# Kernel tuning notes

Hardware: AMD Instinct MI355X
Metric: run time of the kernel (lower is better)

## Reference

```python
"""Hybrid bidirectional encoder trunk (DEPTH layers), applied with shared weights to two request groups.

Per layer (pre-RMSNorm everywhere, plain residual adds):
  h = x + 1/2 * SwiGLU_1(rms(x))                       (macaron half-step FFN)
  u = rms(h) @ W_in                                    (one combined input projection, columns partitioned)
  mix = concat[ MLA(u_mla) , HGRN2_bidir(u_hgrn) ]     (parallel head groups, 512 + 512 = 1024 wide)
  h = h + mix @ W_o                                    (one output projection)
  h = h + 1/2 * SwiGLU_2(rms(h))                       (macaron half-step FFN)
  h = h + sigmoid(rms(h) @ W_pg) * (p[l] @ W_pp)       (per-layer input embedding)
final RMSNorm.

Inputs:  x_prompt (BATCH, SEQ, D_MODEL), x_sample (DEC_BATCH, DEC_SEQ, D_MODEL),
         p_prompt (DEPTH, BATCH, SEQ, 256), p_sample (DEPTH, DEC_BATCH, DEC_SEQ, 256), weights.
Outputs: (y_prompt (BATCH, SEQ, D_MODEL), y_sample (DEC_BATCH, DEC_SEQ, D_MODEL)).
"""
import math
import jax, jax.numpy as jnp
from jax import lax

D_MODEL = 1024
BATCH = 2
SEQ = 16384
DEPTH = 1
DEC_BATCH = 16
DEC_SEQ = 4096

PLE_DIM = 256
D_FF = 2816
EPS = 1e-6
MLA_HEADS = 8
QK_NOPE = 64
QK_ROPE = 32
V_HEAD = 64
Q_LORA = 384
KV_LORA = 256
MLA_WIDTH = MLA_HEADS * V_HEAD
ROPE_BASE = 10000.0
Q_BLOCK = 128
HG_HEADS = 4
HG_DK = 128
HG_DV = 128
HG_KDIM = HG_HEADS * HG_DK
HG_WIDTH = HG_HEADS * HG_DV
CHUNK = 64
D_MIX = MLA_WIDTH + HG_WIDTH
IN_SIZES = (Q_LORA, KV_LORA, QK_ROPE, HG_KDIM, HG_WIDTH, HG_KDIM, HG_KDIM, HG_WIDTH)
D_IN = Q_LORA + KV_LORA + QK_ROPE + 3 * HG_KDIM + 2 * HG_WIDTH


def _rms(x, g):
    xf = x.astype(jnp.float32)
    y = xf * lax.rsqrt(jnp.mean(xf * xf, axis=-1, keepdims=True) + EPS)
    return y.astype(x.dtype) * g


def _swiglu(x, wg, wu, wd):
    return (jax.nn.silu(x @ wg) * (x @ wu)) @ wd


def _rope(x, cos, sin):
    x1, x2 = jnp.split(x, 2, axis=-1)
    return jnp.concatenate([x1 * cos - x2 * sin, x1 * sin + x2 * cos], axis=-1)


def _split_cols(u):
    out = []
    start = 0
    for n in IN_SIZES:
        out.append(u[..., start:start + n])
        start += n
    return out


def _mla(c_q, c_kv, k_r, q_norm, kv_norm, w_uq, w_uk, w_uv):
    """Bidirectional multi-head latent attention. c_q (B,S,Q_LORA), c_kv (B,S,KV_LORA), k_r (B,S,QK_ROPE)."""
    B, S, _ = c_q.shape
    q = (_rms(c_q, q_norm) @ w_uq).reshape(B, S, MLA_HEADS, QK_NOPE + QK_ROPE)
    q_nope, q_rope = q[..., :QK_NOPE], q[..., QK_NOPE:]
    ckv = _rms(c_kv, kv_norm)
    k_nope = (ckv @ w_uk).reshape(B, S, MLA_HEADS, QK_NOPE)
    v = (ckv @ w_uv).reshape(B, S, MLA_HEADS, V_HEAD)
    inv_freq = jnp.exp(jnp.arange(0, QK_ROPE, 2, dtype=jnp.float32) * (-math.log(ROPE_BASE) / QK_ROPE))
    ang = jnp.arange(S, dtype=jnp.float32)[:, None] * inv_freq[None, :]
    cos = jnp.cos(ang).astype(c_q.dtype)
    sin = jnp.sin(ang).astype(c_q.dtype)
    q_rope = _rope(q_rope, cos[:, None, :], sin[:, None, :])
    k_r = _rope(k_r, cos, sin)
    nb = S // Q_BLOCK
    qn = q_nope.reshape(B, nb, Q_BLOCK, MLA_HEADS, QK_NOPE).transpose(1, 0, 2, 3, 4)
    qr = q_rope.reshape(B, nb, Q_BLOCK, MLA_HEADS, QK_ROPE).transpose(1, 0, 2, 3, 4)
    scale = (QK_NOPE + QK_ROPE) ** -0.5

    def block(args):
        qn_b, qr_b = args
        s = (jnp.einsum('bqhd,bkhd->bhqk', qn_b, k_nope)
             + jnp.einsum('bqhr,bkr->bhqk', qr_b, k_r))
        pr = jax.nn.softmax(s.astype(jnp.float32) * scale, axis=-1).astype(v.dtype)
        return jnp.einsum('bhqk,bkhd->bqhd', pr, v)

    o = lax.map(block, (qn, qr))
    return o.transpose(1, 0, 2, 3, 4).reshape(B, S, MLA_WIDTH)


def _hgrn_chunk_scan(q, k, v, logf):
    """S_t = diag(f_t) S_{t-1} + k_t v_t^T, o_t = S_t^T q_t, chunkwise. q,k,logf (B,H,S,DK); v (B,H,S,DV)."""
    B, H, S, dk = q.shape
    dv = v.shape[-1]
    n = S // CHUNK

    def chunks(t):
        return t.reshape(B, H, n, CHUNK, t.shape[-1]).transpose(2, 0, 1, 3, 4)

    lower = jnp.tril(jnp.ones((CHUNK, CHUNK), dtype=bool))[:, :, None]

    def step(state, inp):
        qc, kc, vc, gc = inp
        b = jnp.cumsum(gc, axis=2)
        o_inter = jnp.einsum('bhtk,bhkv->bhtv', qc * jnp.exp(b), state)
        diff = b[:, :, :, None, :] - b[:, :, None, :, :]
        dec = jnp.exp(jnp.where(lower, diff, -jnp.inf))
        a = jnp.einsum('bhtsk,bhsk->bhts', qc[:, :, :, None, :] * dec, kc)
        o = o_inter + jnp.einsum('bhts,bhsv->bhtv', a, vc)
        b_last = b[:, :, -1:, :]
        state = (jnp.exp(b_last[:, :, 0, :])[..., None] * state
                 + jnp.einsum('bhsk,bhsv->bhkv', kc * jnp.exp(b_last - b), vc))
        return state, o

    state0 = jnp.zeros((B, H, dk, dv), jnp.float32)
    _, o = lax.scan(step, state0, (chunks(q), chunks(k), chunks(v), chunks(logf)))
    return o.transpose(1, 2, 0, 3, 4).reshape(B, H, S, dv)


def _hgrn(h_q, h_i, h_ff, h_fb, h_g, lb_f, lb_b, o_norm):
    """Bidirectional HGRN2 head group; returns (B,S,HG_WIDTH)."""
    B, S, _ = h_q.shape

    def heads(t):
        return t.astype(jnp.float32).reshape(B, S, HG_HEADS, -1).transpose(0, 2, 1, 3)

    q = heads(jax.nn.silu(h_q))
    v = heads(h_i)

    def decay(h_f, lb):
        z = h_f.astype(jnp.float32)
        lb = lb.astype(jnp.float32)
        f = lb + (1.0 - lb) * jax.nn.sigmoid(z)
        return heads((1.0 - lb) * jax.nn.sigmoid(-z)), heads(jnp.log(f))

    k_f, g_f = decay(h_ff, lb_f)
    k_b, g_b = decay(h_fb, lb_b)
    o_fwd = _hgrn_chunk_scan(q, k_f, v, g_f)
    o_bwd = jnp.flip(_hgrn_chunk_scan(jnp.flip(q, axis=2), jnp.flip(k_b, axis=2),
                                      jnp.flip(v, axis=2), jnp.flip(g_b, axis=2)), axis=2)
    o = o_fwd + o_bwd
    o = (o * lax.rsqrt(jnp.mean(o * o, axis=-1, keepdims=True) + EPS)
         * o_norm.astype(jnp.float32).reshape(HG_HEADS, 1, HG_DV))
    o = o.transpose(0, 2, 1, 3).reshape(B, S, HG_WIDTH).astype(h_q.dtype)
    return o * jax.nn.silu(h_g)


def _trunk(x, p, ffn1_norm, ffn1_wg, ffn1_wu, ffn1_wd, mix_norm, w_in, q_norm, w_uq,
           kv_norm, w_uk, w_uv, hg_lb, hg_norm, w_o, ffn2_norm, ffn2_wg, ffn2_wu, ffn2_wd,
           ple_norm, w_ple_gate, w_ple_proj, final_norm):
    lb = jnp.cumsum(jax.nn.softmax(hg_lb.astype(jnp.float32), axis=1), axis=1)
    h = x
    for l in range(DEPTH):
        h = h + 0.5 * _swiglu(_rms(h, ffn1_norm[l]), ffn1_wg[l], ffn1_wu[l], ffn1_wd[l])
        u = _rms(h, mix_norm[l]) @ w_in[l]
        c_q, c_kv, k_r, h_q, h_i, h_ff, h_fb, h_g = _split_cols(u)
        mix = jnp.concatenate([
            _mla(c_q, c_kv, k_r, q_norm[l], kv_norm[l], w_uq[l], w_uk[l], w_uv[l]),
            _hgrn(h_q, h_i, h_ff, h_fb, h_g, lb[0, l], lb[1, l], hg_norm[l]),
        ], axis=-1)
        h = h + mix @ w_o[l]
        h = h + 0.5 * _swiglu(_rms(h, ffn2_norm[l]), ffn2_wg[l], ffn2_wu[l], ffn2_wd[l])
        gate = jax.nn.sigmoid(_rms(h, ple_norm[l]) @ w_ple_gate[l])
        h = h + gate * (p[l].astype(h.dtype) @ w_ple_proj[l])
    return _rms(h, final_norm)


def setup_inputs(seed: int = 0) -> dict:
    key = jax.random.key(seed)
    ks = jax.random.split(key, 32)
    f32 = jnp.float32

    def nrm(k, shape, fan_in):
        return jax.random.normal(k, shape, f32) * (fan_in ** -0.5)

    def gain(k, shape):
        return 1.0 + 0.05 * jax.random.normal(k, shape, f32)

    L = DEPTH
    return {
        "x_prompt": jax.random.normal(ks[0], (BATCH, SEQ, D_MODEL), f32),
        "x_sample": jax.random.normal(ks[1], (DEC_BATCH, DEC_SEQ, D_MODEL), f32),
        "p_prompt": jax.random.normal(ks[2], (DEPTH, BATCH, SEQ, PLE_DIM), f32),
        "p_sample": jax.random.normal(ks[3], (DEPTH, DEC_BATCH, DEC_SEQ, PLE_DIM), f32),
        "ffn1_norm": gain(ks[4], (L, D_MODEL)),
        "ffn1_wg": nrm(ks[5], (L, D_MODEL, D_FF), D_MODEL),
        "ffn1_wu": nrm(ks[6], (L, D_MODEL, D_FF), D_MODEL),
        "ffn1_wd": nrm(ks[7], (L, D_FF, D_MODEL), D_FF),
        "mix_norm": gain(ks[8], (L, D_MODEL)),
        "w_in": nrm(ks[9], (L, D_MODEL, D_IN), D_MODEL),
        "q_norm": gain(ks[10], (L, Q_LORA)),
        "w_uq": nrm(ks[11], (L, Q_LORA, MLA_HEADS * (QK_NOPE + QK_ROPE)), Q_LORA),
        "kv_norm": gain(ks[12], (L, KV_LORA)),
        "w_uk": nrm(ks[13], (L, KV_LORA, MLA_HEADS * QK_NOPE), KV_LORA),
        "w_uv": nrm(ks[14], (L, KV_LORA, MLA_HEADS * V_HEAD), KV_LORA),
        "hg_lb": 0.5 * jax.random.normal(ks[15], (2, L + 1, HG_KDIM), f32),
        "hg_norm": gain(ks[16], (L, HG_WIDTH)),
        "w_o": nrm(ks[17], (L, D_MIX, D_MODEL), D_MIX),
        "ffn2_norm": gain(ks[18], (L, D_MODEL)),
        "ffn2_wg": nrm(ks[19], (L, D_MODEL, D_FF), D_MODEL),
        "ffn2_wu": nrm(ks[20], (L, D_MODEL, D_FF), D_MODEL),
        "ffn2_wd": nrm(ks[21], (L, D_FF, D_MODEL), D_FF),
        "ple_norm": gain(ks[22], (L, D_MODEL)),
        "w_ple_gate": nrm(ks[23], (L, D_MODEL, D_MODEL), D_MODEL),
        "w_ple_proj": nrm(ks[24], (L, PLE_DIM, D_MODEL), PLE_DIM),
        "final_norm": gain(ks[25], (D_MODEL,)),
    }


def reference(x_prompt, x_sample, p_prompt, p_sample, ffn1_norm, ffn1_wg, ffn1_wu, ffn1_wd,
              mix_norm, w_in, q_norm, w_uq, kv_norm, w_uk, w_uv, hg_lb, hg_norm, w_o,
              ffn2_norm, ffn2_wg, ffn2_wu, ffn2_wd, ple_norm, w_ple_gate, w_ple_proj, final_norm):
    w = (ffn1_norm, ffn1_wg, ffn1_wu, ffn1_wd, mix_norm, w_in, q_norm, w_uq, kv_norm, w_uk, w_uv,
         hg_lb, hg_norm, w_o, ffn2_norm, ffn2_wg, ffn2_wu, ffn2_wd, ple_norm, w_ple_gate,
         w_ple_proj, final_norm)
    y_prompt = _trunk(x_prompt, p_prompt, *w)
    y_sample = _trunk(x_sample, p_sample, *w)
    return (y_prompt, y_sample)
```

## Files before the change

kernel.hip:

```cpp
#include <hip/hip_runtime.h>
#include <hip/hip_cooperative_groups.h>
#include <cstdio>
#include <cstdint>
namespace cg = cooperative_groups;

constexpr int DM = 1024, T_P = 32768, T_ALL = 98304, S_P = 16384, S_S = 4096;
constexpr int DFF = 2816, NGU = 5632, NIN = 3328, NMLA = 768, NHG = 2560, PLE = 256;
constexpr float EPS = 1e-6f;
__device__ __forceinline__ int row_pos(int row) { return row < T_P ? (row & (S_P - 1)) : (row & (S_S - 1)); }

namespace pg8 {
#define PG8_LAS __attribute__((address_space(3)))
typedef unsigned short bf16_t;
typedef short bf16x8 __attribute__((ext_vector_type(8)));
typedef float f32x4 __attribute__((ext_vector_type(4)));
typedef unsigned u32x4 __attribute__((ext_vector_type(4)));
constexpr int BM = 256, BK = 64, HALF = 128, HTB = HALF * BK * 2  , STAGE_BYTES = 8 * HTB, NXCD = 8, WGM = 8;

__host__ __device__ __forceinline__ int lds_byte(int r, int c) { const int st = (r >> 4) * 2 + (c >> 5), rr = r & 15, cc = c & 31, ob = rr * 64 + cc * 2; return st * 1024 + (ob ^ (((ob >> 9) & 1) << 5)); }
__host__ __device__ __forceinline__ void stage_rc(int b, int& R, int& C) { const int st = b / 1024, sb = b % 1024, swz = sb ^ (((sb >> 9) & 1) << 5); R = (st >> 1) * 16 + swz / 64; C = (st & 1) * 32 + (swz % 64) / 2; }
__host__ __device__ __forceinline__ int perm32(int rho) { const int n = rho >> 4, i = rho & 15; return 8 * (i >> 2) + 4 * n + (i & 3); }

struct Unit { int pm, pn; };
struct Gemm { const bf16_t* A; const bf16_t* Bt; int M, N, K, lda, ldb; };

struct StaticOrder {
    int nM, nN, nwg, G, c;
    __host__ __device__ void init(int M, int N, int G_, int c_) { nM = M / BM; nN = N / BM; nwg = nM * nN; G = G_; c = c_; }
    __host__ __device__ bool next(int i, Unit& u) const {
        const long L = (long)i * G + c; if (L >= nwg) return false;
        int wgid = (int)L; { const int q = nwg / NXCD, r = nwg % NXCD, xcd = wgid % NXCD, off = wgid / NXCD; wgid = (xcd < r ? xcd * (q + 1) : r * (q + 1) + (xcd - r) * q) + off; }
        const int nig = WGM * nN, gid = wgid / nig, fm = gid * WGM, gsz = (nM - fm) < WGM ? (nM - fm) : WGM;
        u.pm = fm + ((wgid % nig) % gsz); u.pn = (wgid % nig) / gsz; return true;
    }
    __device__ __forceinline__ void a_ready(const Unit&) const {}
    __device__ __forceinline__ void done(const Unit&) const {}
};
__device__ __forceinline__ unsigned cvt_pk_bf16(float lo, float hi) { unsigned r; asm volatile("v_cvt_pk_bf16_f32 %0, %1, %2" : "=v"(r) : "v"(lo), "v"(hi)); return r; }
typedef unsigned u32x2 __attribute__((ext_vector_type(2)));
__device__ __forceinline__ float bf2f(unsigned short h) { return __uint_as_float(((unsigned)h) << 16); }
__device__ __forceinline__ float fsigmoid(float x) { return __builtin_amdgcn_rcpf(1.0f + __expf(-x)); }
__device__ __forceinline__ float row_sum4(float s) { s += __shfl_xor(s, 16); s += __shfl_xor(s, 32); return s; }

struct EpiSwiGLU {
    static constexpr bool PERM = true, AFTER_DRAIN = false;
    bf16_t* O; const float* ss;
    __device__ __forceinline__ void operator()(const f32x4 (&acc)[2][2][4][2], const Unit& u, int wr, int wc, int fr, int fq) const {
        const int row0 = u.pm * BM + wr * 64 + fr; const int col0 = u.pn * HALF + wc * 32 + 8 * fq;
#pragma unroll
        for (int ai = 0; ai < 2; ++ai)
#pragma unroll
            for (int m = 0; m < 4; ++m) { const int row = row0 + ai * HALF + m * 16; const float r = rsqrtf(ss[row] * (1.0f / 1024.0f) + 1e-6f);
                float v[8];
#pragma unroll
                for (int n = 0; n < 2; ++n)
#pragma unroll
                    for (int j = 0; j < 4; ++j) { const float g = acc[ai][0][m][n][j] * r, uu = acc[ai][1][m][n][j] * r; v[n * 4 + j] = g * fsigmoid(g) * uu; }
                u32x4 w; w.x = cvt_pk_bf16(v[0], v[1]); w.y = cvt_pk_bf16(v[2], v[3]); w.z = cvt_pk_bf16(v[4], v[5]); w.w = cvt_pk_bf16(v[6], v[7]);
                *(u32x4*)(O + (size_t)row * 2816 + col0) = w; }
    }
};
template <int MODE> struct EpiRes {
    static constexpr bool PERM = true, AFTER_DRAIN = false;
    const float* xp; const float* xs; bf16_t* hb; bf16_t* hout; float* ssout; const float* ssin; const bf16_t* proj;
    __device__ __forceinline__ void operator()(const f32x4 (&acc)[2][2][4][2], const Unit& u, int wr, int wc, int fr, int fq) const {
        const int row0 = u.pm * BM + wr * 64 + fr; const int col0 = u.pn * BM + wc * 32 + 8 * fq;
#pragma unroll
        for (int ai = 0; ai < 2; ++ai)
#pragma unroll
            for (int m = 0; m < 4; ++m) { const int row = row0 + ai * HALF + m * 16; float sq = 0.f; float r3 = 0.f;
                if (MODE == 3) r3 = rsqrtf(ssin[row] * (1.0f / 1024.0f) + 1e-6f);
#pragma unroll
                for (int bj = 0; bj < 2; ++bj) { const size_t off = (size_t)row * 1024 + col0 + bj * HALF; float b[8], v[8];
                    if (MODE == 0) { const float* xr = (row < 32768) ? (xp + off) : (xs + (off - (size_t)32768 * 1024)); const f32x4 b0 = *(const f32x4*)xr, b1 = *(const f32x4*)(xr + 4);
                        b[0] = b0[0]; b[1] = b0[1]; b[2] = b0[2]; b[3] = b0[3]; b[4] = b1[0]; b[5] = b1[1]; b[6] = b1[2]; b[7] = b1[3]; }
                    else { const u32x4 h4 = *(const u32x4*)(hb + off);
                        b[0] = __uint_as_float(h4.x << 16); b[1] = __uint_as_float(h4.x & 0xffff0000u); b[2] = __uint_as_float(h4.y << 16); b[3] = __uint_as_float(h4.y & 0xffff0000u);
                        b[4] = __uint_as_float(h4.z << 16); b[5] = __uint_as_float(h4.z & 0xffff0000u); b[6] = __uint_as_float(h4.w << 16); b[7] = __uint_as_float(h4.w & 0xffff0000u); }
                    if (MODE == 3) { const u32x4 p4 = *(const u32x4*)(proj + off); float pr[8];
                        pr[0] = __uint_as_float(p4.x << 16); pr[1] = __uint_as_float(p4.x & 0xffff0000u); pr[2] = __uint_as_float(p4.y << 16); pr[3] = __uint_as_float(p4.y & 0xffff0000u);
                        pr[4] = __uint_as_float(p4.z << 16); pr[5] = __uint_as_float(p4.z & 0xffff0000u); pr[6] = __uint_as_float(p4.w << 16); pr[7] = __uint_as_float(p4.w & 0xffff0000u);
#pragma unroll
                        for (int j = 0; j < 8; ++j) v[j] = b[j] + fsigmoid(acc[ai][bj][m][j >> 2][j & 3] * r3) * pr[j]; }
                    else {
#pragma unroll
                        for (int j = 0; j < 8; ++j) v[j] = b[j] + acc[ai][bj][m][j >> 2][j & 3] * ((MODE == 1) ? 1.0f : 0.5f); }
#pragma unroll
                    for (int j = 0; j < 8; ++j) sq += v[j] * v[j];
                    u32x4 w; w.x = cvt_pk_bf16(v[0], v[1]); w.y = cvt_pk_bf16(v[2], v[3]); w.z = cvt_pk_bf16(v[4], v[5]); w.w = cvt_pk_bf16(v[6], v[7]);
                    *(u32x4*)(((MODE == 3) ? hout : hb) + off) = w; }
                sq = row_sum4(sq);
                if (fq == 0) atomicAdd(ssout + row, sq); }
    }
};
struct EpiWin {
    static constexpr bool PERM = false, AFTER_DRAIN = false;
    bf16_t* umla; bf16_t* uhg; bf16_t* kr; const float* ss1; float* ssq; float* sskv; const float* ropec; const float* ropes;
    __device__ __forceinline__ void operator()(const f32x4 (&acc)[2][2][4][2], const Unit& u, int wr, int wc, int fr, int fq) const {
        const int row0 = u.pm * BM + wr * 64 + fr; const int pn = u.pn;
        bf16_t* dst; int ld, colt;
        if (pn < 3) { dst = umla; ld = 768; colt = pn * BM; } else { dst = uhg; ld = 2560; colt = (pn - 3) * BM; }
        const int col0 = colt + wc * 32 + 4 * fq;
#pragma unroll
        for (int ai = 0; ai < 2; ++ai)
#pragma unroll
            for (int m = 0; m < 4; ++m) { const int row = row0 + ai * HALF + m * 16; const float r = rsqrtf(ss1[row] * (1.0f / 1024.0f) + 1e-6f);
                float sq0 = 0.f, sq1 = 0.f; f32x4 v[2][2];
#pragma unroll
                for (int bj = 0; bj < 2; ++bj)
#pragma unroll
                    for (int n = 0; n < 2; ++n) { v[bj][n] = acc[ai][bj][m][n] * r; const f32x4 x = v[bj][n]; const float s = (x[0] * x[0] + x[1] * x[1]) + (x[2] * x[2] + x[3] * x[3]); if (bj == 0) sq0 += s; else sq1 += s;
                        u32x2 w; w.x = cvt_pk_bf16(x[0], x[1]); w.y = cvt_pk_bf16(x[2], x[3]); *(u32x2*)(dst + (size_t)row * ld + col0 + bj * HALF + n * 16) = w; }
                if (pn < 3) { float s = (pn == 1) ? sq0 : (sq0 + sq1); s = row_sum4(s); if (fq == 0) atomicAdd((pn == 2 ? sskv : ssq) + row, s); }
                if (pn == 1 && wc == 0) {
                    const int pos = row_pos(row); const f32x4 cs = *(const f32x4*)(ropec + pos * 16 + 4 * fq), sn = *(const f32x4*)(ropes + pos * 16 + 4 * fq);
                    const f32x4 x1 = v[1][0], x2 = v[1][1]; const f32x4 o1 = x1 * cs - x2 * sn, o2 = x1 * sn + x2 * cs;
                    u32x2 w1, w2; w1.x = cvt_pk_bf16(o1[0], o1[1]); w1.y = cvt_pk_bf16(o1[2], o1[3]); w2.x = cvt_pk_bf16(o2[0], o2[1]); w2.y = cvt_pk_bf16(o2[2], o2[3]);
                    *(u32x2*)(kr + (size_t)row * 32 + 4 * fq) = w1; *(u32x2*)(kr + (size_t)row * 32 + 16 + 4 * fq) = w2; } }
    }
};
struct EpiBf {
    static constexpr bool PERM = true, AFTER_DRAIN = false;
    bf16_t* O0; bf16_t* O1; int ld; int split; const float* ss; float inv_n; float mul;
    __device__ __forceinline__ void operator()(const f32x4 (&acc)[2][2][4][2], const Unit& u, int wr, int wc, int fr, int fq) const {
        const int row0 = u.pm * BM + wr * 64 + fr; bf16_t* base = O0; int colt = u.pn * BM; if (u.pn >= split) { base = O1; colt = (u.pn - split) * BM; }
        const int col0 = colt + wc * 32 + 8 * fq;
#pragma unroll
        for (int ai = 0; ai < 2; ++ai)
#pragma unroll
            for (int m = 0; m < 4; ++m) { const int row = row0 + ai * HALF + m * 16; const float r = (ss ? rsqrtf(ss[row] * inv_n + 1e-6f) : 1.0f) * mul;
#pragma unroll
                for (int bj = 0; bj < 2; ++bj) { const f32x4 v0 = acc[ai][bj][m][0] * r, v1 = acc[ai][bj][m][1] * r;
                    u32x4 w; w.x = cvt_pk_bf16(v0[0], v0[1]); w.y = cvt_pk_bf16(v0[2], v0[3]); w.z = cvt_pk_bf16(v1[0], v1[1]); w.w = cvt_pk_bf16(v1[2], v1[3]);
                    *(u32x4*)(base + (size_t)row * ld + col0 + bj * HALF) = w; } }
    }
};
template <class Epi, class Sched, bool ALIGN_EPI = false, bool SP2 = false>
__device__ __forceinline__ void gemm_phase(PG8_LAS unsigned char* lds, const Gemm g, const Sched& S, const Epi& E) {
    int tid_ = threadIdx.x; asm volatile("" : "+v"(tid_)); const int tid = tid_, wid = __builtin_amdgcn_readfirstlane(tid >> 6), lane = tid & 63, wr = wid >> 2, wc = wid & 3, fr = lane & 15, fq = lane >> 4;
    const int K = g.K, nt = K / BK;
    unsigned voffA[2], voffB[2];
#pragma unroll
    for (int i = 0; i < 2; ++i) { int R, C; stage_rc(tid * 16 + i * 8192, R, C); const int Rb = Epi::PERM ? ((R & ~31) + perm32(R & 31)) : R;
        voffA[i] = (unsigned)(R * g.lda + C) * 2u; voffB[i] = (unsigned)(Rb * g.ldb + C) * 2u; }
    const size_t kstep = (size_t)(BK * 2);
    const size_t hstepA = (size_t)HALF * g.lda * 2, hstepB = (size_t)HALF * g.ldb * 2;
    const size_t tstepA = 2 * hstepA, tstepB = 2 * hstepB;
    const unsigned ldsw = (unsigned)wid * 1024u;
    const int aoff = lds_byte(wr * 64 + fr, fq * 8), boff = lds_byte(wc * 32 + fr, fq * 8);
#define PG8_SA(b, h) (((b) * 2 + (h)) * HTB)
#define PG8_SB(b, h) ((4 + (b) * 2 + (h)) * HTB)
#define PG8_STAGE(bufoff, gbase, voff) do { _Pragma("unroll") for (int _i = 0; _i < 2; ++_i) \
        __builtin_amdgcn_global_load_lds((const unsigned*)((const char*)(gbase) + (voff)[_i]), (PG8_LAS unsigned*)(lds + (bufoff) + ldsw + _i * 8192), 16, 0, 0); } while (0)
#define PG8_LDA(dst, b, h) do { _Pragma("unroll") for (int m = 0; m < 4; ++m) _Pragma("unroll") for (int k = 0; k < 2; ++k) dst[m][k] = *(const PG8_LAS bf16x8*)(lds + PG8_SA(b, h) + aoff + m * 2048 + k * 1024); } while (0)
#define PG8_LDB(dst, b, h) do { _Pragma("unroll") for (int n = 0; n < 2; ++n) _Pragma("unroll") for (int k = 0; k < 2; ++k) dst[n][k] = *(const PG8_LAS bf16x8*)(lds + PG8_SB(b, h) + boff + n * 2048 + k * 1024); } while (0)
#define PG8_MMA(ai, bj, At, Bt) do { __builtin_amdgcn_s_setprio(1); _Pragma("unroll") for (int m = 0; m < 4; ++m) _Pragma("unroll") for (int n = 0; n < 2; ++n) _Pragma("unroll") for (int k = 0; k < 2; ++k) \
        acc[ai][bj][m][n] = __builtin_amdgcn_mfma_f32_16x16x32_bf16(Bt[n][k], At[m][k], acc[ai][bj][m][n], 0, 0, 0); __builtin_amdgcn_s_setprio(0); } while (0)
#define PG8_WAIT_V(n) asm volatile("s_waitcnt vmcnt(" #n ")" ::: "memory")
#define PG8_WAIT_L(n) asm volatile("s_waitcnt lgkmcnt(" #n ")" ::: "memory")
#define PG8_BAR __builtin_amdgcn_s_barrier()
#define PG8_SCHED __builtin_amdgcn_sched_barrier(0)
    Unit cur, nxt; int ui = 0;
    if (!S.next(0, cur)) return;
    f32x4 acc[2][2][4][2];
#pragma unroll
    for (int a = 0; a < 2; ++a)
#pragma unroll
        for (int b = 0; b < 2; ++b)
#pragma unroll
            for (int m = 0; m < 4; ++m)
#pragma unroll
                for (int n = 0; n < 2; ++n) acc[a][b][m][n] = (f32x4){0.f, 0.f, 0.f, 0.f};
    bf16x8 At[4][2], B0[2][2], B1[2][2];
    const char* cA = (const char*)g.A + (size_t)cur.pm * tstepA; const char* cB = (const char*)g.Bt + (size_t)cur.pn * tstepB;
    S.a_ready(cur);
    if constexpr (SP2) {
        PG8_STAGE(PG8_SB(0, 0), cB, voffB); PG8_STAGE(PG8_SB(0, 1), cB + hstepB, voffB); PG8_STAGE(PG8_SA(0, 0), cA, voffA); PG8_STAGE(PG8_SA(0, 1), cA + hstepA, voffA);
        if (wr == 1) PG8_BAR;
        PG8_WAIT_V(2); PG8_BAR;
        PG8_STAGE(PG8_SB(1, 0), cB + kstep, voffB); PG8_STAGE(PG8_SA(1, 0), cA + kstep, voffA); PG8_STAGE(PG8_SB(1, 1), cB + hstepB + kstep, voffB);
        PG8_WAIT_V(6); PG8_BAR;
    } else {
        PG8_STAGE(PG8_SB(0, 0), cB, voffB); PG8_STAGE(PG8_SA(0, 0), cA, voffA); PG8_STAGE(PG8_SB(0, 1), cB + hstepB, voffB); PG8_STAGE(PG8_SA(0, 1), cA + hstepA, voffA);
        if (wr == 1) PG8_BAR;
        PG8_WAIT_V(4); PG8_BAR;
        PG8_STAGE(PG8_SB(1, 0), cB + kstep, voffB); PG8_STAGE(PG8_SA(1, 0), cA + kstep, voffA); PG8_STAGE(PG8_SB(1, 1), cB + hstepB + kstep, voffB);
        PG8_WAIT_V(6); PG8_BAR;
    }
    for (;;) {
        const bool has_next = S.next(ui + 1, nxt);
        const char* nA = has_next ? (const char*)g.A + (size_t)nxt.pm * tstepA : cA; const char* nB = has_next ? (const char*)g.Bt + (size_t)nxt.pn * tstepB : cB;
        for (int t = 0; t < nt; t += 2) {
            const bool last = (t == nt - 2);
            const char* a1 = cA + (size_t)(t + 1) * kstep;
            const char* a2 = last ? nA : cA + (size_t)(t + 2) * kstep; const char* b2 = last ? nB : cB + (size_t)(t + 2) * kstep;
            const char* a3 = a2 + kstep; const char* b3 = b2 + kstep;
            if (last && has_next) S.a_ready(nxt);
            if constexpr (SP2) {
            PG8_LDB(B0, 0, 0); PG8_LDB(B1, 0, 1); PG8_SCHED; PG8_LDA(At, 0, 0); PG8_STAGE(PG8_SA(1, 1), a1 + hstepA, voffA);
            PG8_WAIT_V(8); PG8_WAIT_L(0); PG8_BAR; PG8_MMA(0, 0, At, B0); PG8_MMA(0, 1, At, B1); PG8_BAR; PG8_SCHED;
            PG8_LDA(At, 0, 1); PG8_STAGE(PG8_SB(0, 0), b2, voffB); PG8_STAGE(PG8_SB(0, 1), b2 + hstepB, voffB); PG8_STAGE(PG8_SA(0, 0), a2, voffA);
            PG8_WAIT_V(8); PG8_WAIT_L(0); PG8_BAR; PG8_MMA(1, 0, At, B0); PG8_MMA(1, 1, At, B1); PG8_BAR; PG8_SCHED;
            PG8_LDB(B0, 1, 0); PG8_LDB(B1, 1, 1); PG8_SCHED; PG8_LDA(At, 1, 0); PG8_STAGE(PG8_SA(0, 1), a2 + hstepA, voffA);
            PG8_WAIT_V(8); PG8_WAIT_L(0); PG8_BAR; PG8_MMA(0, 0, At, B0); PG8_MMA(0, 1, At, B1); PG8_BAR; PG8_SCHED;
            PG8_LDA(At, 1, 1); PG8_STAGE(PG8_SB(1, 0), b3, voffB); PG8_STAGE(PG8_SB(1, 1), b3 + hstepB, voffB); PG8_STAGE(PG8_SA(1, 0), a3, voffA);
            PG8_WAIT_V(8); PG8_WAIT_L(0); PG8_BAR; PG8_MMA(1, 0, At, B0); PG8_MMA(1, 1, At, B1); PG8_BAR; PG8_SCHED;
            } else {
            PG8_LDB(B0, 0, 0); PG8_SCHED; PG8_LDA(At, 0, 0); PG8_STAGE(PG8_SA(1, 1), a1 + hstepA, voffA);
            PG8_WAIT_L(8); PG8_BAR; PG8_WAIT_L(0); PG8_MMA(0, 0, At, B0); PG8_BAR; PG8_SCHED;
            PG8_LDB(B1, 0, 1); PG8_STAGE(PG8_SB(0, 0), b2, voffB);
            PG8_BAR; PG8_WAIT_L(0); PG8_MMA(0, 1, At, B1); PG8_BAR;
            PG8_LDA(At, 0, 1); PG8_STAGE(PG8_SA(0, 0), a2, voffA);
            PG8_BAR; PG8_WAIT_L(0); PG8_MMA(1, 0, At, B0); PG8_BAR; PG8_SCHED;
            PG8_STAGE(PG8_SB(0, 1), b2 + hstepB, voffB);
            PG8_WAIT_V(6); PG8_BAR; PG8_MMA(1, 1, At, B1); PG8_BAR;
            PG8_LDB(B0, 1, 0); PG8_SCHED; PG8_LDA(At, 1, 0); PG8_STAGE(PG8_SA(0, 1), a2 + hstepA, voffA);
            PG8_WAIT_L(8); PG8_BAR; PG8_WAIT_L(0); PG8_MMA(0, 0, At, B0); PG8_BAR; PG8_SCHED;
            PG8_LDB(B1, 1, 1); PG8_STAGE(PG8_SB(1, 0), b3, voffB);
            PG8_BAR; PG8_WAIT_L(0); PG8_MMA(0, 1, At, B1); PG8_BAR;
            PG8_LDA(At, 1, 1); PG8_STAGE(PG8_SA(1, 0), a3, voffA);
            PG8_BAR; PG8_WAIT_L(0); PG8_MMA(1, 0, At, B0); PG8_BAR; PG8_SCHED;
            PG8_STAGE(PG8_SB(1, 1), b3 + hstepB, voffB);
            PG8_WAIT_V(6); PG8_BAR; PG8_MMA(1, 1, At, B1); PG8_BAR;
            }
        }
        if constexpr (ALIGN_EPI) { if (wr == 0) PG8_BAR; }
        if constexpr (!Epi::AFTER_DRAIN) { E(acc, cur, wr, wc, fr, fq); S.done(cur); }
        if (!has_next) break;
#pragma unroll
        for (int a = 0; a < 2; ++a)
#pragma unroll
            for (int b = 0; b < 2; ++b)
#pragma unroll
                for (int m = 0; m < 4; ++m)
#pragma unroll
                    for (int n = 0; n < 2; ++n) acc[a][b][m][n] = (f32x4){0.f, 0.f, 0.f, 0.f};
        cur = nxt; cA = nA; cB = nB; ++ui;
        if constexpr (ALIGN_EPI) { if (wr == 1) PG8_BAR; }
    }
    PG8_WAIT_V(0);
    if constexpr (!ALIGN_EPI) { if (wr == 0) PG8_BAR; }
    PG8_BAR;
    if constexpr (Epi::AFTER_DRAIN) { E.fused(acc, cur, wr, wc, fr, fq, lds, wid, lane); S.done(cur); }
#undef PG8_SA
#undef PG8_SB
#undef PG8_STAGE
#undef PG8_LDA
#undef PG8_LDB
#undef PG8_MMA
#undef PG8_WAIT_V
#undef PG8_WAIT_L
#undef PG8_BAR
#undef PG8_SCHED
}
}

namespace att {
typedef unsigned short bf16_t;
using bf16x8 = __attribute__((ext_vector_type(8))) short;
using s16x4  = __attribute__((ext_vector_type(4))) short;
using f32x16 = __attribute__((ext_vector_type(16))) float;
using u32x4  = __attribute__((ext_vector_type(4))) unsigned;
constexpr int NW = 8, QBLK = 32, KVBLK = 64;
constexpr float SCALE = 0.10206207261596575f;
constexpr float THR = 8.f;
constexpr int LDQ = 768, LDKN = 512, LDKR = 32, LDV = 512, LDO = 1024;
constexpr int SHM_V = 64 * 128 * 2, SHM_K = 64 * 128 * 2;
#define KSWZ(row, colB) ((row) * 256 + ((colB) ^ (((row) & 7) << 4)))
#define SBAR() __builtin_amdgcn_sched_barrier(0)
__device__ __forceinline__ int crow(int r, int hi) { return (r & 3) + 8 * (r >> 2) + 4 * hi; }
__device__ __forceinline__ unsigned cvtpk(float lo, float hi) { unsigned r; asm volatile("v_cvt_pk_bf16_f32 %0, %1, %2" : "=v"(r) : "v"(lo), "v"(hi)); return r; }
template <bool FIRST> __device__ __forceinline__ void partialSM(f32x16& p0, f32x16& p1, float& m_ref, f32x16& negm, float& alpha) {
  constexpr float THR2 = THR * 1.4426950408889634f;
  float pmax = p0[0];
#pragma unroll
  for (int r = 1; r < 16; ++r) pmax = fmaxf(pmax, p0[r]);
#pragma unroll
  for (int r = 0; r < 16; ++r) pmax = fmaxf(pmax, p1[r]);
  { auto rr = __builtin_amdgcn_permlane32_swap(__float_as_uint(pmax), __float_as_uint(pmax), false, false);
    pmax = fmaxf(__uint_as_float(rr[0]), __uint_as_float(rr[1])); }
  alpha = 1.f;
  if (FIRST || !__builtin_expect(__all(pmax <= THR2), 1)) {
    const float dl = FIRST ? pmax : fmaxf(pmax, 0.f);
    m_ref += dl; alpha = FIRST ? 1.f : __builtin_amdgcn_exp2f(-dl);
#pragma unroll
    for (int r = 0; r < 16; ++r) { p0[r] -= dl; p1[r] -= dl; }
#pragma unroll
    for (int r = 0; r < 16; ++r) negm[r] = -m_ref;
    asm volatile("" : "+v"(negm));
  }
#pragma unroll
  for (int r = 0; r < 16; ++r) p0[r] = __builtin_amdgcn_exp2f(p0[r]);
}
__device__ __forceinline__ void finishSM(f32x16& p0, f32x16& p1, bf16x8& pa0, bf16x8& pa1, bf16x8& pa2, bf16x8& pa3) {
#pragma unroll
  for (int r = 0; r < 16; ++r) p1[r] = __builtin_amdgcn_exp2f(p1[r]);
#define PK4(P, BASE, OUT) do { unsigned a0 = cvtpk(P[BASE + 0], P[BASE + 1]), a1 = cvtpk(P[BASE + 2], P[BASE + 3]);   \
    unsigned b0 = cvtpk(P[BASE + 4], P[BASE + 5]), b1 = cvtpk(P[BASE + 6], P[BASE + 7]);                              \
    auto r0 = __builtin_amdgcn_permlane32_swap(a0, b0, false, false); auto r1 = __builtin_amdgcn_permlane32_swap(a1, b1, false, false); \
    u32x4 w = {r0[0], r1[0], r0[1], r1[1]}; OUT = *reinterpret_cast<bf16x8*>(&w); } while (0)
  PK4(p0, 0, pa0); PK4(p0, 8, pa1); PK4(p1, 0, pa2); PK4(p1, 8, pa3);
#undef PK4
}
__device__ __forceinline__ void qkt(f32x16& p0, f32x16& p1, const bf16_t* Ks, const bf16x8* qr, const f32x16& negm, int r32, int hi) {
#pragma unroll
  for (int d0 = 0; d0 < 6; ++d0) { int cb = (d0 * 16 + hi * 8) * 2;
    bf16x8 b0 = *reinterpret_cast<const bf16x8*>((const char*)Ks + KSWZ(r32, cb));
    bf16x8 b1 = *reinterpret_cast<const bf16x8*>((const char*)Ks + KSWZ(32 + r32, cb));
    if (d0 == 0) { p0 = __builtin_amdgcn_mfma_f32_32x32x16_bf16(b0, qr[0], negm, 0, 0, 0); p1 = __builtin_amdgcn_mfma_f32_32x32x16_bf16(b1, qr[0], negm, 0, 0, 0); }
    else { p0 = __builtin_amdgcn_mfma_f32_32x32x16_bf16(b0, qr[d0], p0, 0, 0, 0); p1 = __builtin_amdgcn_mfma_f32_32x32x16_bf16(b1, qr[d0], p1, 0, 0, 0); } }
}
__device__ __forceinline__ int v_st(int k, int c) { const int kk = (k & ~0xC) | ((k & 4) << 1) | ((k & 8) >> 1); return ((kk >> 3) * 4 + (c >> 5)) * 512 + ((kk & 7) * 32 + (c & 31)) * 2; }
__device__ __forceinline__ int v_rd_base(int lane) { return ((lane & 3) << 3) | (((lane >> 2) & 3) << 6) | (((lane >> 4) & 1) << 5) | (((lane >> 5) & 1) << 8); }
constexpr int v_rd_off(int d0, int ks, int half) { return d0 * 512 + ks * 4096 + half * 2048; }
template <int OFF> __device__ __forceinline__ s16x4 tr_read(int vb) {
  s16x4 r; asm volatile("ds_read_b64_tr_b16 %0, %1 offset:%2" : "=&v"(r) : "v"(vb), "i"(OFF) : "memory"); return r;
}
template <int D0> __device__ __forceinline__ void pv_one(f32x16& od, int vb, bf16x8 pa0, bf16x8 pa1, bf16x8 pa2, bf16x8 pa3) {
  const s16x4 l0 = tr_read<v_rd_off(D0, 0, 0)>(vb), h0 = tr_read<v_rd_off(D0, 0, 1)>(vb), l1 = tr_read<v_rd_off(D0, 1, 0)>(vb), h1 = tr_read<v_rd_off(D0, 1, 1)>(vb);
  const s16x4 l2 = tr_read<v_rd_off(D0, 2, 0)>(vb), h2 = tr_read<v_rd_off(D0, 2, 1)>(vb), l3 = tr_read<v_rd_off(D0, 3, 0)>(vb), h3 = tr_read<v_rd_off(D0, 3, 1)>(vb);
  asm volatile("s_waitcnt lgkmcnt(0)" ::: "memory"); SBAR();
#define PK(L, H) (bf16x8){L[0], L[1], L[2], L[3], H[0], H[1], H[2], H[3]}
  od = __builtin_amdgcn_mfma_f32_32x32x16_bf16(pa0, PK(l0, h0), od, 0, 0, 0);
  od = __builtin_amdgcn_mfma_f32_32x32x16_bf16(pa1, PK(l1, h1), od, 0, 0, 0);
  od = __builtin_amdgcn_mfma_f32_32x32x16_bf16(pa2, PK(l2, h2), od, 0, 0, 0);
  od = __builtin_amdgcn_mfma_f32_32x32x16_bf16(pa3, PK(l3, h3), od, 0, 0, 0);
#undef PK
}
__device__ __forceinline__ void pv_d0(f32x16* o, f32x16& osum, int vb, bf16x8 pa0, bf16x8 pa1, bf16x8 pa2, bf16x8 pa3) {
  pv_one<0>(o[0], vb, pa0, pa1, pa2, pa3); pv_one<1>(o[1], vb, pa0, pa1, pa2, pa3);
  const short one = (short)0x3F80; const bf16x8 ones = {one, one, one, one, one, one, one, one};
  osum = __builtin_amdgcn_mfma_f32_32x32x16_bf16(pa0, ones, osum, 0, 0, 0); osum = __builtin_amdgcn_mfma_f32_32x32x16_bf16(pa1, ones, osum, 0, 0, 0);
  osum = __builtin_amdgcn_mfma_f32_32x32x16_bf16(pa2, ones, osum, 0, 0, 0); osum = __builtin_amdgcn_mfma_f32_32x32x16_bf16(pa3, ones, osum, 0, 0, 0);
}
__device__ __forceinline__ void attn_unit(const bf16_t* __restrict__ Qb, const bf16_t* __restrict__ KNh, const bf16_t* __restrict__ KRb, const bf16_t* __restrict__ Vh,
                                          bf16_t* __restrict__ Ob, int seq, int qrow0, const float* __restrict__ ropec, const float* __restrict__ ropes, char* lds) {
  int tid_ = threadIdx.x; asm volatile("" : "+v"(tid_)); const int tid = tid_, wid = __builtin_amdgcn_readfirstlane(tid >> 6), lane = tid & 63, r32 = lane & 31, hi = lane >> 5;
  bf16_t* V_lds = (bf16_t*)lds; bf16_t* K_lds = (bf16_t*)(lds + 3 * SHM_V);
  float* ws = (float*)(lds + 3 * SHM_V + 3 * SHM_K) + wid * 64; float* al_l = ws + 32;
  float m_ref = 0.f; f32x16 o[2] = {}; f32x16 osum = {}; f32x16 negm = {}; asm volatile("" : "+v"(negm)); bf16x8 qr[6];
  const bf16_t* Qw = Qb + (long)(wid * QBLK + r32) * LDQ + hi * 8;
#pragma unroll
  for (int d0 = 0; d0 < 6; ++d0) qr[d0] = *reinterpret_cast<const bf16x8*>(Qw + d0 * 16);
  {
    const int pos = row_pos(qrow0 + wid * QBLK + r32); const float* cp = ropec + pos * 16 + 8 * hi; const float* sp = ropes + pos * 16 + 8 * hi;
    unsigned w1[4], w2[4];
#pragma unroll
    for (int e = 0; e < 8; e += 2) { float o1[2], o2[2];
#pragma unroll
      for (int f = 0; f < 2; ++f) { const float x1 = __uint_as_float(((unsigned)(unsigned short)qr[4][e + f]) << 16), x2 = __uint_as_float(((unsigned)(unsigned short)qr[5][e + f]) << 16); const float c = cp[e + f], s = sp[e + f];
        o1[f] = x1 * c - x2 * s; o2[f] = x1 * s + x2 * c; }
      w1[e >> 1] = cvtpk(o1[0], o1[1]); w2[e >> 1] = cvtpk(o2[0], o2[1]); }
    u32x4 v1 = {w1[0], w1[1], w1[2], w1[3]}, v2 = {w2[0], w2[1], w2[2], w2[3]}; qr[4] = *reinterpret_cast<bf16x8*>(&v1); qr[5] = *reinterpret_cast<bf16x8*>(&v2); }
  const int srow = tid >> 3, sch = tid & 7, srow2 = tid >> 2, sch2 = tid & 3;
  const bf16_t* kp = KNh + (long)srow * LDKN + 8 * sch; const bf16_t* vp = Vh + (long)srow * LDV + 8 * sch; const bf16_t* rp = KRb + (long)(srow2 & 63) * LDKR + 8 * sch2;
  const int kst = KSWZ(srow, 16 * sch), vst = v_st(srow, 8 * sch), rst = KSWZ(srow2 & 63, 128 + 16 * sch2);
  const bool has_r = wid < 4;
  constexpr int BUF = SHM_V;
  const int vb0 = (int)(uintptr_t)V_lds + v_rd_base(lane);
  struct { bf16x8 v, k, r; } sr_[2];
#define SLOAD(i, k0) do { sr_[i].v = *reinterpret_cast<const bf16x8*>(vp + (long)(k0) * LDV); sr_[i].k = *reinterpret_cast<const bf16x8*>(kp + (long)(k0) * LDKN); \
    if (has_r) sr_[i].r = *reinterpret_cast<const bf16x8*>(rp + (long)(k0) * LDKR); } while (0)
#define SWRITE(off, i) do { *(bf16x8*)((char*)V_lds + (off) + vst) = sr_[i].v; *(bf16x8*)((char*)K_lds + (off) + kst) = sr_[i].k; \
    if (has_r) *(bf16x8*)((char*)K_lds + (off) + rst) = sr_[i].r; } while (0)
#define SWAIT() do { if (has_r) asm volatile("s_waitcnt vmcnt(3)" ::: "memory"); else asm volatile("s_waitcnt vmcnt(2)" ::: "memory"); } while (0)
#define RESC(a) do { if (__any((a) < 1.f)) { if (hi == 0) al_l[r32] = (a); asm volatile("s_waitcnt lgkmcnt(0)" ::: "memory"); \
    _Pragma("unroll") for (int r = 0; r < 16; ++r) { const float f_ = al_l[crow(r, hi)]; o[0][r] *= f_; o[1][r] *= f_; osum[r] *= f_; } } } while (0)
#define ROT() do { const int t_ = o_prev; o_prev = o_cur; o_cur = o_next; o_next = t_; } while (0)
  f32x16 pA0, pA1, pB0, pB1; float alA, alB; bf16x8 pa0, pa1, pa2, pa3; const int NT = seq / KVBLK;
  constexpr int SE = 0, SO = 1;
  int o_prev = 2 * BUF, o_cur = 0, o_next = BUF;
  SLOAD(SE, 0); asm volatile("s_waitcnt vmcnt(0)" ::: "memory"); SWRITE(0, SE); __syncthreads();
  qkt(pA0, pA1, K_lds, qr, negm, r32, hi); partialSM<true>(pA0, pA1, m_ref, negm, alA);
  SLOAD(SO, KVBLK); if (2 < NT) SLOAD(SE, 2 * KVBLK);
  SWAIT(); SWRITE(BUF, SO); __syncthreads();
  ROT();
  for (int j = 1; j + 1 < NT; j += 2) {
    SBAR(); qkt(pB0, pB1, (bf16_t*)((char*)K_lds + o_cur), qr, negm, r32, hi);
    finishSM(pA0, pA1, pa0, pa1, pa2, pa3); SBAR();
    SLOAD(SO, (j + 2) * KVBLK); SBAR();
    pv_d0(o, osum, vb0 + o_prev, pa0, pa1, pa2, pa3); partialSM<false>(pB0, pB1, m_ref, negm, alB);
    SWAIT(); SWRITE(o_next, SE);
    RESC(alB); __syncthreads(); ROT();
    SBAR(); qkt(pA0, pA1, (bf16_t*)((char*)K_lds + o_cur), qr, negm, r32, hi);
    finishSM(pB0, pB1, pa0, pa1, pa2, pa3); SBAR();
    if (j + 3 < NT) SLOAD(SE, (j + 3) * KVBLK); SBAR();
    pv_d0(o, osum, vb0 + o_prev, pa0, pa1, pa2, pa3); partialSM<false>(pA0, pA1, m_ref, negm, alA);
    SWAIT(); SWRITE(o_next, SO);
    RESC(alA); __syncthreads(); ROT();
  }
  SBAR(); qkt(pB0, pB1, (bf16_t*)((char*)K_lds + o_cur), qr, negm, r32, hi);
  finishSM(pA0, pA1, pa0, pa1, pa2, pa3); SBAR();
  pv_d0(o, osum, vb0 + o_prev, pa0, pa1, pa2, pa3); partialSM<false>(pB0, pB1, m_ref, negm, alB);
  RESC(alB);
  finishSM(pB0, pB1, pa0, pa1, pa2, pa3); SBAR();
  pv_d0(o, osum, vb0 + o_cur, pa0, pa1, pa2, pa3);
  float rli[16];
#pragma unroll
  for (int r = 0; r < 16; ++r) rli[r] = __builtin_amdgcn_rcpf(osum[r]);
  bf16_t* Ow = Ob + (long)(wid * QBLK) * LDO;
#pragma unroll
  for (int r = 0; r < 16; ++r) { int orow = crow(r, hi);
#pragma unroll
    for (int d0 = 0; d0 < 2; ++d0) { const unsigned w = cvtpk(o[d0][r] * rli[r], 0.f); Ow[(long)orow * LDO + d0 * 32 + r32] = (bf16_t)(w & 0xffffu); } }
  __syncthreads();
#undef SLOAD
#undef SWRITE
#undef SWAIT
#undef RESC
#undef ROT
}
#undef KSWZ
#undef SBAR
}
namespace hg {
typedef unsigned short bf16_t;
using bf16x8 = __attribute__((ext_vector_type(8))) short;
using f32x16 = __attribute__((ext_vector_type(16))) float;
using f32x4  = __attribute__((ext_vector_type(4))) float;
using u32x4  = __attribute__((ext_vector_type(4))) unsigned;
#define SWZ256(row, colB) ((row) * 256 + ((colB) ^ (((row) & 7) << 4)))
#define SWZ128(row, colB) ((row) * 128 + ((colB) ^ (((((row) >> 4) ^ (row)) & 7) << 4)))
constexpr int GS = 132;
constexpr int L_ST = 0, L_QH = 32768, L_KH = 49152, L_KT = 65536, L_VT = 81920, L_GB = 98304, L_SEG = 98304 + 64 * GS * 4, L_DD = L_SEG + 2048, L_LB = L_DD + 512;
__device__ __forceinline__ int crow(int r, int hi) { return (r & 3) + 8 * (r >> 2) + 4 * hi; }
__device__ __forceinline__ unsigned cvtpk(float lo, float hi) { unsigned r; asm volatile("v_cvt_pk_bf16_f32 %0, %1, %2" : "=v"(r) : "v"(lo), "v"(hi)); return r; }
__device__ __forceinline__ float bf2f(unsigned short h) { return __uint_as_float(((unsigned)h) << 16); }
template <int MODE> __device__ __forceinline__ void chain(const bf16_t* __restrict__ U, float* __restrict__ OP, const float* __restrict__ hg_lb, int rowbase, int S, int h, int dir, int tau0, int nchunk,
                                                   const float* __restrict__ slot_in, float* __restrict__ slot_out, float* __restrict__ dseg_out, char* lds) {
  int tid_ = threadIdx.x; asm volatile("" : "+v"(tid_)); const int tid = tid_, wid = __builtin_amdgcn_readfirstlane(tid >> 6), lane = tid & 63, r32 = lane & 31, hi = lane >> 5;
  float* GB = (float*)(lds + L_GB); float* SEG = (float*)(lds + L_SEG); float* DD = (float*)(lds + L_DD); float* LB = (float*)(lds + L_LB);
  char* ST = lds + L_ST; char* QH = lds + L_QH; char* KH = lds + L_KH; char* KT = lds + L_KT; char* VT = lds + L_VT; char* AL = lds + L_GB;
  if (tid < 128) { const float a0 = hg_lb[dir * 1024 + h * 128 + tid], a1 = hg_lb[dir * 1024 + 512 + h * 128 + tid]; LB[tid] = 1.0f / (1.0f + __expf(a1 - a0)); }
  f32x16 sacc[2]; sacc[0] = f32x16{}; sacc[1] = f32x16{};
  if (MODE == 3) {
    if (slot_in) {
#pragma unroll
      for (int i = 0; i < 2; ++i)
#pragma unroll
        for (int r = 0; r < 16; ++r) sacc[i][r] = slot_in[(32 * (wid & 3) + crow(r, hi)) * 128 + 32 * (2 * (wid >> 2) + i) + r32];
    }
#pragma unroll
    for (int i = 0; i < 2; ++i)
#pragma unroll
      for (int r = 0; r < 16; ++r) *(bf16_t*)(ST + SWZ256(32 * (wid & 3) + crow(r, hi), 2 * (32 * (2 * (wid >> 2) + i) + r32))) = (bf16_t)(cvtpk(sacc[i][r], 0.f) & 0xffffu);
  }
  float dseg = 1.0f;
  const int tau = tid >> 3, c0 = (tid & 7) * 16, segt = tau >> 4;
  const bf16_t* Ub = U + (size_t)rowbase * 2560 + h * 128 + c0;
  const size_t offq = 0, offv = 512, offf = (size_t)(2 + dir) * 512;
  float* OPd = OP + (size_t)dir * T_ALL * 512;
  bf16x8 nq0 = {}, nq1 = {}, nv0, nv1, nf0, nf1;
  { const int t1 = tau0 + tau; const int tok = dir ? (S - 1 - t1) : t1; const bf16_t* p = Ub + (size_t)tok * 2560;
    if (MODE == 3) { nq0 = *(const bf16x8*)(p + offq); nq1 = *(const bf16x8*)(p + offq + 8); } nv0 = *(const bf16x8*)(p + offv); nv1 = *(const bf16x8*)(p + offv + 8); nf0 = *(const bf16x8*)(p + offf); nf1 = *(const bf16x8*)(p + offf + 8); }
  __syncthreads();
  for (int ci = 0; ci < nchunk; ++ci) {
    const bf16x8 qv[2] = {nq0, nq1}, vv[2] = {nv0, nv1}, fv[2] = {nf0, nf1};
    { const int cn = (ci + 1 < nchunk) ? ci + 1 : ci; const int t2 = tau0 + cn * 64 + tau; const int tok = dir ? (S - 1 - t2) : t2; const bf16_t* p = Ub + (size_t)tok * 2560;
      if (MODE == 3) { nq0 = *(const bf16x8*)(p + offq); nq1 = *(const bf16x8*)(p + offq + 8); } nv0 = *(const bf16x8*)(p + offv); nv1 = *(const bf16x8*)(p + offv + 8); nf0 = *(const bf16x8*)(p + offf); nf1 = *(const bf16x8*)(p + offf + 8); }
    float qq[16], kk[16];
#pragma unroll
    for (int j = 0; j < 16; ++j) {
      const float z = bf2f((unsigned short)fv[j >> 3][j & 7]); const float x = bf2f((unsigned short)qv[j >> 3][j & 7]);
      const float lbv = LB[c0 + j]; const float sg = __builtin_amdgcn_rcpf(1.0f + __expf(-z)); const float f = lbv + (1.0f - lbv) * sg;
      kk[j] = 1.0f - f; qq[j] = (MODE == 3) ? x * __builtin_amdgcn_rcpf(1.0f + __expf(-x)) : 0.f;
      GB[tau * GS + c0 + j] = __logf(f);
    }
    __syncthreads();
    { const int k = tid & 127, seg = tid >> 7; float run = 0.f;
#pragma unroll
      for (int j = 0; j < 16; ++j) { run += GB[(16 * seg + j) * GS + k]; GB[(16 * seg + j) * GS + k] = run; }
      SEG[seg * 128 + k] = run; }
    __syncthreads();
    { unsigned qh[8] = {}, kh[8] = {};
#pragma unroll
      for (int j = 0; j < 16; j += 2) {
        float g2[2], gl2[2];
#pragma unroll
        for (int e = 0; e < 2; ++e) { const int col = c0 + j + e; const float s0 = SEG[col], s1 = SEG[128 + col], s2 = SEG[256 + col];
          const float off = (segt >= 1 ? s0 : 0.f) + (segt >= 2 ? s1 : 0.f) + (segt >= 3 ? s2 : 0.f);
          g2[e] = GB[tau * GS + col] + off; gl2[e] = GB[63 * GS + col] + ((s0 + s1) + s2); }
        if (MODE == 3) { const float ea = __expf(g2[0]), eb = __expf(g2[1]);
          qh[j >> 1] = cvtpk(qq[j] * ea, qq[j + 1] * eb);
          kh[j >> 1] = cvtpk(kk[j] * __expf(fminf(-g2[0], 80.f)), kk[j + 1] * __expf(fminf(-g2[1], 80.f))); }
        const unsigned kt = cvtpk(kk[j] * __expf(gl2[0] - g2[0]), kk[j + 1] * __expf(gl2[1] - g2[1]));
        *(bf16_t*)(KT + SWZ128(c0 + j, 2 * tau)) = (bf16_t)(kt & 0xffffu); *(bf16_t*)(KT + SWZ128(c0 + j + 1, 2 * tau)) = (bf16_t)(kt >> 16);
        *(bf16_t*)(VT + SWZ128(c0 + j, 2 * tau)) = (bf16_t)vv[j >> 3][j & 7]; *(bf16_t*)(VT + SWZ128(c0 + j + 1, 2 * tau)) = (bf16_t)vv[(j + 1) >> 3][(j + 1) & 7];
        if (tau == 63) { DD[c0 + j] = __expf(gl2[0]); DD[c0 + j + 1] = __expf(gl2[1]); }
      }
      if (MODE == 3) {
      *(u32x4*)(QH + SWZ256(tau, 2 * c0)) = (u32x4){qh[0], qh[1], qh[2], qh[3]}; *(u32x4*)(QH + SWZ256(tau, 2 * c0 + 16)) = (u32x4){qh[4], qh[5], qh[6], qh[7]};
      *(u32x4*)(KH + SWZ256(tau, 2 * c0)) = (u32x4){kh[0], kh[1], kh[2], kh[3]}; *(u32x4*)(KH + SWZ256(tau, 2 * c0 + 16)) = (u32x4){kh[4], kh[5], kh[6], kh[7]}; }
    }
    __syncthreads();
    if (MODE == 3 && wid < 4 && wid != 1) { const int ti = wid >> 1, si = wid & 1; f32x16 a = f32x16{};
#pragma unroll
      for (int k8 = 0; k8 < 8; ++k8) { const int cb = (16 * k8 + 8 * hi) * 2;
        const bf16x8 av = *(const bf16x8*)(QH + SWZ256(32 * ti + r32, cb)); const bf16x8 bv = *(const bf16x8*)(KH + SWZ256(32 * si + r32, cb));
        a = __builtin_amdgcn_mfma_f32_32x32x16_bf16(av, bv, a, 0, 0, 0); }
#pragma unroll
      for (int r = 0; r < 16; ++r) { const int tl = 32 * ti + crow(r, hi), sl = 32 * si + r32; const float val = (sl <= tl) ? a[r] : 0.f;
        *(bf16_t*)(AL + SWZ128(tl, 2 * sl)) = (bf16_t)(cvtpk(val, 0.f) & 0xffffu); } }
    if (MODE == 3) __syncthreads();
    { const int th = wid >> 2, vb = wid & 3;
      if (MODE == 3) { f32x16 o = f32x16{};
      const int nks = th ? 4 : 2;
      for (int ks = 0; ks < nks; ++ks) { const int cb = (16 * ks + 8 * hi) * 2;
        const bf16x8 av = *(const bf16x8*)(AL + SWZ128(32 * th + r32, cb)); const bf16x8 bv = *(const bf16x8*)(VT + SWZ128(32 * vb + r32, cb));
        o = __builtin_amdgcn_mfma_f32_32x32x16_bf16(av, bv, o, 0, 0, 0); }
#pragma unroll
      for (int k8 = 0; k8 < 8; ++k8) { const int cb = (16 * k8 + 8 * hi) * 2;
        const bf16x8 av = *(const bf16x8*)(QH + SWZ256(32 * th + r32, cb)); const bf16x8 bv = *(const bf16x8*)(ST + SWZ256(32 * vb + r32, cb));
        o = __builtin_amdgcn_mfma_f32_32x32x16_bf16(av, bv, o, 0, 0, 0); }
#pragma unroll
      for (int r = 0; r < 16; ++r) { const int t2 = tau0 + ci * 64 + 32 * th + crow(r, hi); const int tok = dir ? (S - 1 - t2) : t2;
        OPd[(size_t)(rowbase + tok) * 512 + h * 128 + 32 * vb + r32] = o[r]; }
      } else { if (tid < 128) dseg *= DD[tid]; }
#pragma unroll
      for (int i = 0; i < 2; ++i) { const int kb = 2 * th + i; const float dk = DD[32 * kb + r32];
#pragma unroll
        for (int r = 0; r < 16; ++r) sacc[i][r] *= dk;
#pragma unroll
        for (int ks = 0; ks < 4; ++ks) { const int cb = (16 * ks + 8 * hi) * 2;
          const bf16x8 av = *(const bf16x8*)(VT + SWZ128(32 * vb + r32, cb)); const bf16x8 bv = *(const bf16x8*)(KT + SWZ128(32 * kb + r32, cb));
          sacc[i] = __builtin_amdgcn_mfma_f32_32x32x16_bf16(av, bv, sacc[i], 0, 0, 0); } }
    }
    __syncthreads();
    if (MODE == 3) { const int th = wid >> 2, vb = wid & 3;
#pragma unroll
      for (int i = 0; i < 2; ++i) { const int kb = 2 * th + i;
#pragma unroll
        for (int r = 0; r < 16; ++r) *(bf16_t*)(ST + SWZ256(32 * vb + crow(r, hi), 2 * (32 * kb + r32))) = (bf16_t)(cvtpk(sacc[i][r], 0.f) & 0xffffu); } }
  }
  if (MODE == 1) {
#pragma unroll
    for (int i = 0; i < 2; ++i)
#pragma unroll
      for (int r = 0; r < 16; ++r) slot_out[(32 * (wid & 3) + crow(r, hi)) * 128 + 32 * (2 * (wid >> 2) + i) + r32] = sacc[i][r];
    if (tid < 128) dseg_out[tid] = dseg;
  }
  __syncthreads();
}
#undef SWZ256
#undef SWZ128
}
typedef unsigned short bf16_t;
typedef float f32x4 __attribute__((ext_vector_type(4)));
typedef unsigned u32x4 __attribute__((ext_vector_type(4)));
typedef unsigned u32x2 __attribute__((ext_vector_type(2)));
typedef short bf16x8 __attribute__((ext_vector_type(8)));
#define LAS __attribute__((address_space(3)))
constexpr size_t MiB = 1u << 20;
constexpr size_t WS_SS = 0;
constexpr size_t WS_ROPEC = 4 * MiB, WS_ROPES = 5 * MiB;
constexpr size_t WS_W1GU = 16 * MiB, WS_W1D = 27 * MiB, WS_WIN = 33 * MiB, WS_WUQ = 40 * MiB, WS_WUKV = 41 * MiB, WS_WO = 42 * MiB, WS_W2GU = 44 * MiB, WS_W2D = 55 * MiB, WS_WPG = 61 * MiB, WS_WPP = 63 * MiB;
constexpr size_t WS_HB = 64 * MiB;
constexpr size_t WS_BIG = 256 * MiB;
constexpr size_t WS_UHG = WS_BIG, WS_UMLA = WS_BIG + 480 * MiB, WS_MIX = WS_BIG + 480 * MiB, WS_ACT = WS_BIG, WS_PROJ = WS_BIG;
constexpr size_t WS_PB = 928 * MiB;
constexpr size_t WS_SLOT = 976 * MiB;
constexpr size_t WS_DSEG = 8 * MiB;
constexpr size_t WS_END = 1024 * MiB;
constexpr size_t DO_Q = 0, DO_KN = 144 * MiB, DO_V = 240 * MiB, DO_KR = 336 * MiB;
constexpr int LDS_BYTES = 147456;
constexpr int LDS_BARST = 147392;
constexpr size_t WS_BAR = 12 * MiB;
#define XB_TMO      128
#define XB_XCNT(j)  (256  + 64 * (j))
#define XB_XSUB(j)  (1280 + 64 * (j))
#define XB_XGEN(j)  (2304 + 64 * (j))
#define XB_TOP      3328
#define XB_TOPGEN   3392
#define XCD_BAR_WORDS 3456
#define XB_SPIN_CAP (1u << 18)

__device__ __forceinline__ unsigned xb_ld(unsigned* p)              { return __hip_atomic_load(p, __ATOMIC_RELAXED, __HIP_MEMORY_SCOPE_AGENT); }
__device__ __forceinline__ unsigned xb_add(unsigned* p, unsigned v) { return __hip_atomic_fetch_add(p, v, __ATOMIC_RELAXED, __HIP_MEMORY_SCOPE_AGENT); }
__device__ __forceinline__ unsigned xb_xcc_id() { return (unsigned)__builtin_amdgcn_s_getreg((3 << 11) | 20) & 0xFu; }
#define XB_SPIN(cond, bar) do { unsigned _sp = 0; while (cond) { __builtin_amdgcn_s_sleep(1); \
    if ((++_sp & 255u) == 0u) { if (xb_ld(&(bar)[XB_TMO])) break; if (_sp > XB_SPIN_CAP) { atomicAdd(&(bar)[XB_TMO], 1u); break; } } } } while (0)

struct XcdBarrier {
    unsigned* bar; unsigned x;
    volatile LAS unsigned* st;
};

__device__ __forceinline__ XcdBarrier xcd_barrier_post(unsigned* bar, volatile LAS unsigned* st) {
    XcdBarrier b; b.bar = bar; b.x = xb_xcc_id(); b.st = st;
    if (threadIdx.x == 0) (void)xb_add(&bar[XB_XCNT(b.x)], 1u);
    return b;
}
__device__ __forceinline__ void xcd_barrier_complete(unsigned* bar, unsigned x, unsigned& nloc, unsigned& nx) {
    const unsigned G = gridDim.x * gridDim.y * gridDim.z;
    unsigned sum, cnt, mine, sp = 0u;
    for (;;) {
        sum = 0u; cnt = 0u; mine = 0u;
#pragma unroll
        for (unsigned j = 0; j < 16; ++j) { const unsigned c = xb_ld(&bar[XB_XCNT(j)]); sum += c; cnt += (c > 0u) ? 1u : 0u; mine = (j == x) ? c : mine; }
        if (sum == G) break;
        __builtin_amdgcn_s_sleep(1);
        if ((++sp & 255u) == 0u) { if (xb_ld(&bar[XB_TMO])) break; if (sp > XB_SPIN_CAP) { atomicAdd(&bar[XB_TMO], 1u); break; } }
    }
    nloc = mine > 0u ? mine : 1u; nx = cnt > 0u ? cnt : 1u;
}

__device__ __forceinline__ void xcd_barrier(const XcdBarrier& b) {
    asm volatile("s_waitcnt vmcnt(0)" ::: "memory");
    __syncthreads();
    if (threadIdx.x == 0) {
        unsigned* bar = b.bar;
        __builtin_amdgcn_s_waitcnt(0);
        unsigned nloc = b.st[0], nx = b.st[1];
        if (nloc == 0u) { xcd_barrier_complete(bar, b.x, nloc, nx); b.st[0] = nloc; b.st[1] = nx; }
        const unsigned old = xb_add(&bar[XB_XSUB(b.x)], 1u);
        const unsigned gen = old / nloc;
        if (old + 1u == (gen + 1u) * nloc) {
            __builtin_amdgcn_fence(__ATOMIC_RELEASE, "agent");
            asm volatile("s_waitcnt vmcnt(0)" ::: "memory");
            const unsigned og = xb_add(&bar[XB_TOP], 1u);
            const unsigned tg = og / nx;
            if (og + 1u == (tg + 1u) * nx) xb_add(&bar[XB_TOPGEN], 1u);
            else XB_SPIN(xb_ld(&bar[XB_TOPGEN]) == tg, bar);
            __builtin_amdgcn_fence(__ATOMIC_ACQUIRE, "agent");
            xb_add(&bar[XB_XGEN(b.x)], 1u);
            asm volatile("s_waitcnt vmcnt(0)" ::: "memory");
        } else {
            XB_SPIN(xb_ld(&bar[XB_XGEN(b.x)]) == gen, bar);
            __builtin_amdgcn_fence(__ATOMIC_ACQUIRE, "agent");
            asm volatile("s_waitcnt vmcnt(0)" ::: "memory");
        }
    }
    __syncthreads();
}


struct Params {
  const float* in[26];
  float* out; unsigned char* ws;
};

__device__ __forceinline__ unsigned f2bf(float f) { unsigned u = __builtin_bit_cast(unsigned, f); return (u + 0x7fffu + ((u >> 16) & 1u)) >> 16; }
__device__ __forceinline__ unsigned pk2(float lo, float hi) { return f2bf(lo) | (f2bf(hi) << 16); }
__device__ __forceinline__ float wave_sum(float v) {
#pragma unroll
  for (int o = 1; o < 64; o <<= 1) v += __shfl_xor(v, o);
  return v;
}
__device__ __forceinline__ void prep_item(const float* W, int ld, int col0, const float* fold, bf16_t* WT, int K, int n0, int k0, float* scr, int lane) {
#pragma unroll 8
  for (int i = 0; i < 32; ++i) { const int kk = 2 * i + (lane >> 5); float v = 0.f; if (W) { v = W[(size_t)(k0 + kk) * ld + col0 + (lane & 31)]; if (fold) v *= fold[k0 + kk]; } scr[kk * 33 + (lane & 31)] = v; }
  asm volatile("s_waitcnt lgkmcnt(0)" ::: "memory");
  const int c = lane & 7;
#pragma unroll
  for (int j = 0; j < 4; ++j) { const int n = (lane >> 3) + 8 * j; const float* s = scr + (8 * c) * 33 + n;
    u32x4 o; o.x = pk2(s[0 * 33], s[1 * 33]); o.y = pk2(s[2 * 33], s[3 * 33]); o.z = pk2(s[4 * 33], s[5 * 33]); o.w = pk2(s[6 * 33], s[7 * 33]);
    *(u32x4*)(WT + (size_t)(n0 + n) * K + k0 + 8 * c) = o; }
  asm volatile("s_waitcnt lgkmcnt(0)" ::: "memory");
}
__device__ __forceinline__ void sincos_d(double x, float& s, float& c) {
  const double TWO_PI = 6.283185307179586476925286766559, INV_2PI = 0.15915494309189533576888376337251;
  double k = __builtin_rint(x * INV_2PI); double r = x - k * TWO_PI;
  const double HALF_PI = 1.5707963267948966192313216916398;
  double q = __builtin_rint(r * 0.63661977236758134308); double y = r - q * HALF_PI; int qi = ((int)q) & 3;
  double y2 = y * y;
  double sp = y * (1.0 + y2 * (-1.0 / 6 + y2 * (1.0 / 120 + y2 * (-1.0 / 5040 + y2 * (1.0 / 362880 + y2 * (-1.0 / 39916800 + y2 * (1.0 / 6227020800.0)))))));
  double cp = 1.0 + y2 * (-0.5 + y2 * (1.0 / 24 + y2 * (-1.0 / 720 + y2 * (1.0 / 40320 + y2 * (-1.0 / 3628800 + y2 * (1.0 / 479001600.0 + y2 * (-1.0 / 87178291200.0)))))));
  double ss, cc;
  if (qi == 0) { ss = sp; cc = cp; } else if (qi == 1) { ss = cp; cc = -sp; } else if (qi == 2) { ss = -sp; cc = -cp; } else { ss = -cp; cc = sp; }
  s = (float)ss; c = (float)cc;
}

__device__ __forceinline__ void p0_prologue(const Params& P, unsigned char* ws, char* lds) {
  int tid_ = threadIdx.x; asm volatile("" : "+v"(tid_)); const int tid = tid_, lane = tid & 63, wave = tid >> 6;
  const int gw = blockIdx.x * 8 + wave, NGW = gridDim.x * 8;
  float* scr = (float*)(lds + wave * 16384);
  constexpr int NJ = 10;
  const int jN[NJ] = {NGU, 1024, NIN, 768, 1024, 1024, NGU, 1024, 1024, 1024};
  const int jK[NJ] = {1024, DFF, 1024, 384, 256, 1024, 1024, DFF, 1024, 256};
  int total = 0;
#pragma unroll
  for (int j = 0; j < NJ; ++j) total += (jN[j] / 32) * (jK[j] / 64);
  for (int it = gw; it < total; it += NGW) {
    int r = it, job = 0;
#pragma unroll
    for (int j = 0; j < NJ; ++j) { const int cnt = (jN[j] / 32) * (jK[j] / 64); if (job == j && r >= cnt) { r -= cnt; job = j + 1; } }
    int N = 0, K = 0;
#pragma unroll
    for (int j = 0; j < NJ; ++j) if (job == j) { N = jN[j]; K = jK[j]; }
    const int nblk = N / 32, kb = r / nblk, nb = r % nblk, k0 = 64 * kb, n0 = 32 * nb;
    const float* W = nullptr; int ld = 0, col0 = 0; const float* fold = nullptr; bf16_t* WT = nullptr;
    if (job == 0 || job == 6) { const int t = n0 >> 8, half = (n0 >> 7) & 1, j0 = n0 & 127; const int b = (job == 0) ? 5 : 19;
      W = P.in[b + half]; ld = DFF; col0 = 128 * t + j0; fold = P.in[(job == 0) ? 4 : 18]; WT = (bf16_t*)(ws + ((job == 0) ? WS_W1GU : WS_W2GU)); }
    else if (job == 1 || job == 7) { W = P.in[(job == 1) ? 7 : 21]; ld = 1024; col0 = n0; WT = (bf16_t*)(ws + ((job == 1) ? WS_W1D : WS_W2D)); }
    else if (job == 2) { ld = 3232; fold = P.in[8]; WT = (bf16_t*)(ws + WS_WIN); W = P.in[9];
      if (n0 < 384) col0 = n0; else if (n0 < 416) col0 = 640 + (n0 - 384); else if (n0 < 512) W = nullptr; else if (n0 < 768) col0 = 384 + (n0 - 512); else col0 = 672 + (n0 - 768); }
    else if (job == 3) { W = P.in[11]; ld = 768; col0 = n0; fold = P.in[10]; WT = (bf16_t*)(ws + WS_WUQ); }
    else if (job == 4) { if (n0 < 512) { W = P.in[13]; col0 = n0; } else { W = P.in[14]; col0 = n0 - 512; } ld = 512; fold = P.in[12]; WT = (bf16_t*)(ws + WS_WUKV); }
    else if (job == 5) { W = P.in[17]; ld = 1024; col0 = n0; WT = (bf16_t*)(ws + WS_WO); }
    else if (job == 8) { W = P.in[23]; ld = 1024; col0 = n0; fold = P.in[22]; WT = (bf16_t*)(ws + WS_WPG); }
    else { W = P.in[24]; ld = 1024; col0 = n0; WT = (bf16_t*)(ws + WS_WPP); }
    prep_item(W, ld, col0, fold, WT, K, n0, k0, scr, lane);
  }
  float* ss = (float*)(ws + WS_SS); bf16_t* HB = (bf16_t*)(ws + WS_HB); bf16_t* PB = (bf16_t*)(ws + WS_PB);
  for (int m = gw; m < T_ALL; m += NGW) {
    const float* xr = (m < T_P) ? P.in[0] + (size_t)m * DM : P.in[1] + (size_t)(m - T_P) * DM;
    const f32x4* x4 = (const f32x4*)xr + lane; float s = 0.f; f32x4 v[4];
#pragma unroll
    for (int j = 0; j < 4; ++j) { v[j] = x4[64 * j]; s += (v[j][0] * v[j][0] + v[j][1] * v[j][1]) + (v[j][2] * v[j][2] + v[j][3] * v[j][3]); }
    s = wave_sum(s);
    u32x2* o8 = (u32x2*)(HB + (size_t)m * DM) + lane;
#pragma unroll
    for (int j = 0; j < 4; ++j) { u32x2 w; w.x = pk2(v[j][0], v[j][1]); w.y = pk2(v[j][2], v[j][3]); o8[64 * j] = w; }
    const float* pr = (m < T_P) ? P.in[2] + (size_t)m * PLE : P.in[3] + (size_t)(m - T_P) * PLE;
    const f32x4 pv = ((const f32x4*)pr)[lane]; u32x2 w; w.x = pk2(pv[0], pv[1]); w.y = pk2(pv[2], pv[3]); ((u32x2*)(PB + (size_t)m * PLE))[lane] = w;
    if (lane < 7) ss[(size_t)lane * T_ALL + m] = (lane == 0) ? s : 0.f;
  }
  float* rc = (float*)(ws + WS_ROPEC); float* rs = (float*)(ws + WS_ROPES);
  for (int e = blockIdx.x * 512 + tid; e < S_P * 16; e += gridDim.x * 512) {
    const int pos = e >> 4, i = e & 15;
    const float cst = (float)(-9.210340371976184 / 32.0); const float arg = (float)(2 * i) * cst;
    const double a = (double)arg; const double nn = __builtin_rint(a * 1.4426950408889634); const double rr = a - nn * 0.69314718055994530942;
    double ex = 1.0 + rr * (1.0 + rr * (0.5 + rr * (1.0 / 6 + rr * (1.0 / 24 + rr * (1.0 / 120 + rr * (1.0 / 720 + rr * (1.0 / 5040 + rr * (1.0 / 40320 + rr * (1.0 / 362880 + rr * (1.0 / 3628800 + rr * (1.0 / 39916800)))))))))));
    ex = ex * __builtin_ldexp(1.0, (int)nn);
    const float invf = (float)ex; const float ang = (float)pos * invf;
    float sv, cv; sincos_d((double)ang, sv, cv); rc[e] = cv; rs[e] = sv;
  }
}
__device__ __forceinline__ void hg_combine(const float* OP, const bf16_t* U, const float* hg_norm, bf16_t* MIX) {
  int tid_ = threadIdx.x; asm volatile("" : "+v"(tid_)); const int lane = tid_ & 63, wave = tid_ >> 6; const int gw = blockIdx.x * 8 + wave, NGW = gridDim.x * 8;
  f32x4 gn0 = *(const f32x4*)(hg_norm + 8 * lane), gn1 = *(const f32x4*)(hg_norm + 8 * lane + 4);
  for (int m = gw; m < T_ALL; m += NGW) {
    const float* a = OP + (size_t)m * 512 + 8 * lane; const float* b = a + (size_t)T_ALL * 512;
    f32x4 o0 = *(const f32x4*)a + *(const f32x4*)b, o1 = *(const f32x4*)(a + 4) + *(const f32x4*)(b + 4);
    float s = (o0[0] * o0[0] + o0[1] * o0[1]) + (o0[2] * o0[2] + o0[3] * o0[3]) + (o1[0] * o1[0] + o1[1] * o1[1]) + (o1[2] * o1[2] + o1[3] * o1[3]);
    s += __shfl_xor(s, 1); s += __shfl_xor(s, 2); s += __shfl_xor(s, 4); s += __shfl_xor(s, 8);
    const float r = rsqrtf(s * (1.0f / 128.0f) + EPS);
    const bf16x8 g = *(const bf16x8*)(U + (size_t)m * 2560 + 2048 + 8 * lane);
    float ov[8] = {o0[0], o0[1], o0[2], o0[3], o1[0], o1[1], o1[2], o1[3]}; float gnv[8] = {gn0[0], gn0[1], gn0[2], gn0[3], gn1[0], gn1[1], gn1[2], gn1[3]};
    unsigned w[4];
#pragma unroll
    for (int j = 0; j < 8; j += 2) { float r2[2];
#pragma unroll
      for (int e = 0; e < 2; ++e) { const float x = __uint_as_float(((unsigned)(unsigned short)g[j + e]) << 16); const float sl = x * __builtin_amdgcn_rcpf(1.0f + __expf(-x)); r2[e] = ov[j + e] * r * gnv[j + e] * sl; }
      w[j >> 1] = pk2(r2[0], r2[1]); }
    *(u32x4*)(MIX + (size_t)m * 1024 + 512 + 8 * lane) = (u32x4){w[0], w[1], w[2], w[3]};
  }
}
__device__ __forceinline__ void final_norm(float* out, const bf16_t* h4, const float* ss4, const float* fn) {
  int tid_ = threadIdx.x; asm volatile("" : "+v"(tid_)); const int lane = tid_ & 63, wave = tid_ >> 6; const int gw = blockIdx.x * 8 + wave, NGW = gridDim.x * 8;
  f32x4 g[2][2];
#pragma unroll
  for (int j = 0; j < 2; ++j) { g[j][0] = *(const f32x4*)(fn + 512 * j + 8 * lane); g[j][1] = *(const f32x4*)(fn + 512 * j + 8 * lane + 4); }
  for (int m = gw; m < T_ALL; m += NGW) {
    const float r = rsqrtf(ss4[m] * (1.0f / 1024.0f) + EPS);
#pragma unroll
    for (int j = 0; j < 2; ++j) { const u32x4 h = *(const u32x4*)(h4 + (size_t)m * DM + 512 * j + 8 * lane);
      f32x4 a, b; a[0] = __uint_as_float(h.x << 16); a[1] = __uint_as_float(h.x & 0xffff0000u); a[2] = __uint_as_float(h.y << 16); a[3] = __uint_as_float(h.y & 0xffff0000u);
      b[0] = __uint_as_float(h.z << 16); b[1] = __uint_as_float(h.z & 0xffff0000u); b[2] = __uint_as_float(h.w << 16); b[3] = __uint_as_float(h.w & 0xffff0000u);
      float* o = out + (size_t)m * DM + 512 * j + 8 * lane; *(f32x4*)o = a * r * g[j][0]; *(f32x4*)(o + 4) = b * r * g[j][1]; }
  }
}

#define GSYNC() xcd_barrier(xbar)

template <class Epi> __device__ __forceinline__ void run_gemm(LAS unsigned char* lds, const bf16_t* A, int lda, const bf16_t* Bt, int ldb, int N, int K, const Epi& E) {
  pg8::Gemm g{A, Bt, T_ALL, N, K, lda, ldb}; pg8::StaticOrder S; S.init(T_ALL, N, (int)gridDim.x, (int)blockIdx.x);
  pg8::gemm_phase<Epi, pg8::StaticOrder, true, true>(lds, g, S, E);
}

__global__ void __launch_bounds__(512, 2) mk_fwd(Params P) {
  extern __shared__ __attribute__((aligned(16))) unsigned char lds[];
  unsigned char* ws = P.ws; float* out = P.out; unsigned char* dob = (unsigned char*)P.out;
  LAS unsigned char* l3 = (LAS unsigned char*)lds;
  float* ss = (float*)(ws + WS_SS);
  float* ss0 = ss, *ss1 = ss + T_ALL, *ss2 = ss + 2 * (size_t)T_ALL, *ss3 = ss + 3 * (size_t)T_ALL, *ss4 = ss + 4 * (size_t)T_ALL, *ssq = ss + 5 * (size_t)T_ALL, *sskv = ss + 6 * (size_t)T_ALL;
  const float* ropec = (const float*)(ws + WS_ROPEC); const float* ropes = (const float*)(ws + WS_ROPES);
  bf16_t* HB = (bf16_t*)(ws + WS_HB); bf16_t* ACT = (bf16_t*)(ws + WS_ACT); bf16_t* UHG = (bf16_t*)(ws + WS_UHG); bf16_t* UMLA = (bf16_t*)(ws + WS_UMLA);
  bf16_t* MIX = (bf16_t*)(ws + WS_MIX); bf16_t* H4B = (bf16_t*)(ws + WS_MIX);     bf16_t* PROJ = (bf16_t*)(ws + WS_PROJ); bf16_t* PB = (bf16_t*)(ws + WS_PB);
  bf16_t* Qb = (bf16_t*)(dob + DO_Q); bf16_t* KN = (bf16_t*)(dob + DO_KN); bf16_t* Vb = (bf16_t*)(dob + DO_V); bf16_t* KR = (bf16_t*)(dob + DO_KR);

  if (threadIdx.x < 16) ((LAS unsigned*)(l3 + LDS_BARST))[threadIdx.x] = 0u;
  if (blockIdx.x == 0) { for (int i = threadIdx.x; i < XCD_BAR_WORDS; i += 512) __hip_atomic_store((unsigned*)(ws + WS_BAR) + i, 0u, __ATOMIC_RELAXED, __HIP_MEMORY_SCOPE_AGENT); }
  p0_prologue(P, ws, (char*)lds);
  cg::this_grid().sync();
  const XcdBarrier xbar = xcd_barrier_post((unsigned*)(ws + WS_BAR), (volatile LAS unsigned*)(l3 + LDS_BARST));
  { pg8::EpiSwiGLU E{ACT, ss0}; run_gemm(l3, HB, 1024, (const bf16_t*)(ws + WS_W1GU), 1024, NGU, 1024, E); }
  GSYNC();
  { pg8::EpiRes<2> E{nullptr, nullptr, HB, nullptr, ss1, nullptr, nullptr}; run_gemm(l3, ACT, DFF, (const bf16_t*)(ws + WS_W1D), DFF, 1024, DFF, E); }
  GSYNC();
  { pg8::EpiWin E{UMLA, UHG, KR, ss1, ssq, sskv, ropec, ropes}; run_gemm(l3, HB, 1024, (const bf16_t*)(ws + WS_WIN), 1024, NIN, 1024, E); }
  GSYNC();
  { pg8::EpiBf E{Qb, Qb, 768, 1000, ssq, 1.0f / 384.0f, att::SCALE * 1.4426950408889634f}; run_gemm(l3, UMLA, 768, (const bf16_t*)(ws + WS_WUQ), 384, 768, 384, E); }
  { pg8::EpiBf E{KN, Vb, 512, 2, sskv, 1.0f / 256.0f, 1.0f}; run_gemm(l3, UMLA + 512, 768, (const bf16_t*)(ws + WS_WUKV), 256, 1024, 256, E); }
  GSYNC();
  {
    const int G = gridDim.x, bx = blockIdx.x;
    if (G == 256) {
      const int xcd = bx & 7, idx = bx >> 3;
      for (int i = 0; i < 12; ++i) {
        int rowbase, seq, h, qb;
        if (i < 4) { const int pair = 2 * xcd + (i >> 1); const int b = pair >> 3; h = pair & 7; qb = idx * 2 + (i & 1); rowbase = b * S_P; seq = S_P; }
        else { const int j = i - 4; const int pair = 16 * xcd + 2 * j + (idx >> 4); const int b = pair >> 3; h = pair & 7; qb = idx & 15; rowbase = T_P + b * S_S; seq = S_S; }
        att::attn_unit(Qb + (size_t)(rowbase + qb * 256) * 768 + h * 96, KN + (size_t)rowbase * 512 + h * 64, KR + (size_t)rowbase * 32, Vb + (size_t)rowbase * 512 + h * 64,
                       MIX + (size_t)(rowbase + qb * 256) * 1024 + h * 64, seq, rowbase + qb * 256, ropec, ropes, (char*)lds);
      }
    } else {
      for (int u = bx; u < 3072; u += G) {
        int rowbase, seq, h, qb;
        if (u < 1024) { const int pair = u >> 6; const int b = pair >> 3; h = pair & 7; qb = u & 63; rowbase = b * S_P; seq = S_P; }
        else { const int v = u - 1024; const int pair = v >> 4; const int b = pair >> 3; h = pair & 7; qb = v & 15; rowbase = T_P + b * S_S; seq = S_S; }
        att::attn_unit(Qb + (size_t)(rowbase + qb * 256) * 768 + h * 96, KN + (size_t)rowbase * 512 + h * 64, KR + (size_t)rowbase * 32, Vb + (size_t)rowbase * 512 + h * 64,
                       MIX + (size_t)(rowbase + qb * 256) * 1024 + h * 64, seq, rowbase + qb * 256, ropec, ropes, (char*)lds);
      }
    }
  }
  GSYNC();
  {
    float* SLOT = (float*)(ws + WS_SLOT); float* DSEG = (float*)(ws + WS_DSEG);
    for (int u = blockIdx.x; u < 768; u += gridDim.x) {
      int chainid, seg, nseg;
      if (u < 256) { chainid = u >> 4; seg = u & 15; nseg = 16; } else { const int u2 = u - 256; chainid = 16 + (u2 >> 2); seg = u2 & 3; nseg = 4; }
      if (seg == nseg - 1) continue;
      int rowbase, S, h, dir;
      if (chainid < 16) { const int b = chainid >> 3; h = (chainid >> 1) & 3; dir = chainid & 1; rowbase = b * S_P; S = S_P; }
      else { const int c2 = chainid - 16; const int b = c2 >> 3; h = (c2 >> 1) & 3; dir = c2 & 1; rowbase = T_P + b * S_S; S = S_S; }
      hg::chain<1>(UHG, out, P.in[15], rowbase, S, h, dir, seg * 1024, 16, nullptr, SLOT + (size_t)u * 16384, DSEG + (size_t)u * 128, (char*)lds);
    }
  }
  GSYNC();
  {
    float* SLOT = (float*)(ws + WS_SLOT); const float* DSEG = (const float*)(ws + WS_DSEG);
    int tid_ = threadIdx.x; asm volatile("" : "+v"(tid_));
    for (int e = blockIdx.x * 512 + tid_; e < 144 * 16384; e += gridDim.x * 512) {
      const int chainid = e >> 14, el = e & 16383, k = el & 127;
      int u0, nseg; if (chainid < 16) { u0 = chainid * 16; nseg = 16; } else { u0 = 256 + (chainid - 16) * 4; nseg = 4; }
      float Sv = 0.f;
      for (int s = 1; s < nseg; ++s) { float* sl = SLOT + (size_t)(u0 + s - 1) * 16384 + el; Sv = DSEG[(size_t)(u0 + s - 1) * 128 + k] * Sv + *sl; *sl = Sv; }
    }
  }
  GSYNC();
  {
    const float* SLOT = (const float*)(ws + WS_SLOT);
    for (int u = blockIdx.x; u < 768; u += gridDim.x) {
      int chainid, seg;
      if (u < 256) { chainid = u >> 4; seg = u & 15; } else { const int u2 = u - 256; chainid = 16 + (u2 >> 2); seg = u2 & 3; }
      int rowbase, S, h, dir;
      if (chainid < 16) { const int b = chainid >> 3; h = (chainid >> 1) & 3; dir = chainid & 1; rowbase = b * S_P; S = S_P; }
      else { const int c2 = chainid - 16; const int b = c2 >> 3; h = (c2 >> 1) & 3; dir = c2 & 1; rowbase = T_P + b * S_S; S = S_S; }
      hg::chain<3>(UHG, out, P.in[15], rowbase, S, h, dir, seg * 1024, 16, seg ? SLOT + (size_t)(u - 1) * 16384 : nullptr, nullptr, nullptr, (char*)lds);
    }
  }
  GSYNC();
  hg_combine(out, UHG, P.in[16], MIX);
  GSYNC();
  { pg8::EpiRes<1> E{nullptr, nullptr, HB, nullptr, ss2, nullptr, nullptr}; run_gemm(l3, MIX, 1024, (const bf16_t*)(ws + WS_WO), 1024, 1024, 1024, E); }
  GSYNC();
  { pg8::EpiSwiGLU E{ACT, ss2}; run_gemm(l3, HB, 1024, (const bf16_t*)(ws + WS_W2GU), 1024, NGU, 1024, E); }
  GSYNC();
  { pg8::EpiRes<2> E{nullptr, nullptr, HB, nullptr, ss3, nullptr, nullptr}; run_gemm(l3, ACT, DFF, (const bf16_t*)(ws + WS_W2D), DFF, 1024, DFF, E); }
  GSYNC();
  { pg8::EpiBf E{PROJ, PROJ, 1024, 1000, nullptr, 0.f, 1.0f}; run_gemm(l3, PB, 256, (const bf16_t*)(ws + WS_WPP), 256, 1024, 256, E); }
  GSYNC();
  { pg8::EpiRes<3> E{nullptr, nullptr, HB, H4B, ss4, ss3, PROJ}; run_gemm(l3, HB, 1024, (const bf16_t*)(ws + WS_WPG), 1024, 1024, 1024, E); }
  GSYNC();
  final_norm(out, H4B, ss4, P.in[25]);
}

extern "C" void kernel_launch(void* const* d_in, const int* in_sizes, int n_in, void* d_out, int out_size, void* d_ws, size_t ws_size, hipStream_t stream) {
  static int grid = 0;
  if (grid == 0) {
    if (n_in != 26 || out_size != T_ALL * DM || ws_size < WS_END) { fprintf(stderr, "kernel_launch: unexpected shapes n_in %d out %d ws %zu\n", n_in, out_size, ws_size); grid = -1; return; }
    int dev = 0, cus = 0, per_cu = 0;
    if (hipGetDevice(&dev) != hipSuccess || hipDeviceGetAttribute(&cus, hipDeviceAttributeMultiprocessorCount, dev) != hipSuccess) { grid = -1; return; }
    if (hipFuncSetAttribute((const void*)mk_fwd, hipFuncAttributeMaxDynamicSharedMemorySize, LDS_BYTES) != hipSuccess) { fprintf(stderr, "kernel_launch: LDS attribute failed\n"); grid = -1; return; }
    if (hipOccupancyMaxActiveBlocksPerMultiprocessor(&per_cu, (const void*)mk_fwd, 512, LDS_BYTES) != hipSuccess || per_cu < 1) { fprintf(stderr, "kernel_launch: occupancy query says %d\n", per_cu); per_cu = 1; }
    (void)hipGetLastError();
    grid = cus;
  }
  if (grid < 0) return;
  Params p{};
  for (int i = 0; i < 26; ++i) p.in[i] = (const float*)d_in[i];
  p.out = (float*)d_out; p.ws = (unsigned char*)d_ws;
  void* args[] = {&p};
  hipError_t e = hipLaunchCooperativeKernel((void*)mk_fwd, dim3(grid), dim3(512), args, LDS_BYTES, stream);
  if (e != hipSuccess) fprintf(stderr, "cooperative launch failed: %s (grid %d)\n", hipGetErrorString(e), grid);
}
```

Baseline: 8.081 ms.

## Overlap HGRN chunk-state passes with MLA, use exp2 intrinsics, widen epilogue stores

The HGRN segment-state pass and the cross-segment scan are moved ahead of the MLA attention stage. The scan's global sync now coincides with the one before attention, so two grid-wide barriers are removed and the recurrence work can overlap with MLA. Sigmoid, exp and log are rewritten with the exp2/log natively supported intrinsics, with log-gates implicitly in base 2. The W_in epilogue switches to permuted 16-byte nontemporal stores, and the weight prep permutes columns to match. Prep and row-norm work is split across wave groups with two-row unrolling, and the scan loop is unrolled. The base-2 gate change and the column permutation carry correctness risk if any consumer of these values was not updated.

```diff
diff --git a/kernel.hip b/kernel.hip
--- a/kernel.hip
+++ b/kernel.hip
@@ -39,7 +39,7 @@
 __device__ __forceinline__ unsigned cvt_pk_bf16(float lo, float hi) { unsigned r; asm volatile("v_cvt_pk_bf16_f32 %0, %1, %2" : "=v"(r) : "v"(lo), "v"(hi)); return r; }
 typedef unsigned u32x2 __attribute__((ext_vector_type(2)));
 __device__ __forceinline__ float bf2f(unsigned short h) { return __uint_as_float(((unsigned)h) << 16); }
-__device__ __forceinline__ float fsigmoid(float x) { return __builtin_amdgcn_rcpf(1.0f + __expf(-x)); }
+__device__ __forceinline__ float fsigmoid(float x) { return __builtin_amdgcn_rcpf(1.0f + __builtin_amdgcn_exp2f(-1.4426950408889634f * x)); }
 __device__ __forceinline__ float row_sum4(float s) { s += __shfl_xor(s, 16); s += __shfl_xor(s, 32); return s; }
 
 struct EpiSwiGLU {
@@ -51,13 +51,15 @@
         for (int ai = 0; ai < 2; ++ai)
 #pragma unroll
             for (int m = 0; m < 4; ++m) { const int row = row0 + ai * HALF + m * 16; const float r = rsqrtf(ss[row] * (1.0f / 1024.0f) + 1e-6f);
-                float v[8];
-#pragma unroll
-                for (int n = 0; n < 2; ++n)
-#pragma unroll
-                    for (int j = 0; j < 4; ++j) { const float g = acc[ai][0][m][n][j] * r, uu = acc[ai][1][m][n][j] * r; v[n * 4 + j] = g * fsigmoid(g) * uu; }
-                u32x4 w; w.x = cvt_pk_bf16(v[0], v[1]); w.y = cvt_pk_bf16(v[2], v[3]); w.z = cvt_pk_bf16(v[4], v[5]); w.w = cvt_pk_bf16(v[6], v[7]);
-                *(u32x4*)(O + (size_t)row * 2816 + col0) = w; }
+                const float c1 = -1.4426950408889634f * r, r2 = r * r;
+                f32x4 vv[2];
+#pragma unroll
+                for (int n = 0; n < 2; ++n) { const f32x4 a = acc[ai][0][m][n], b = acc[ai][1][m][n]; const f32x4 m1 = a * c1; f32x4 d;
+                    d[0] = __builtin_amdgcn_exp2f(m1[0]); d[1] = __builtin_amdgcn_exp2f(m1[1]); d[2] = __builtin_amdgcn_exp2f(m1[2]); d[3] = __builtin_amdgcn_exp2f(m1[3]);
+                    d = d + 1.0f; f32x4 inv; inv[0] = __builtin_amdgcn_rcpf(d[0]); inv[1] = __builtin_amdgcn_rcpf(d[1]); inv[2] = __builtin_amdgcn_rcpf(d[2]); inv[3] = __builtin_amdgcn_rcpf(d[3]);
+                    vv[n] = (a * b) * (inv * r2); }
+                u32x4 w; w.x = cvt_pk_bf16(vv[0][0], vv[0][1]); w.y = cvt_pk_bf16(vv[0][2], vv[0][3]); w.z = cvt_pk_bf16(vv[1][0], vv[1][1]); w.w = cvt_pk_bf16(vv[1][2], vv[1][3]);
+                __builtin_nontemporal_store(w, (u32x4*)(O + (size_t)row * 2816 + col0)); }
     }
 };
 template <int MODE> struct EpiRes {
@@ -94,23 +96,24 @@
     }
 };
 struct EpiWin {
-    static constexpr bool PERM = false, AFTER_DRAIN = false;
+    static constexpr bool PERM = true, AFTER_DRAIN = false;
     bf16_t* umla; bf16_t* uhg; bf16_t* kr; const float* ss1; float* ssq; float* sskv; const float* ropec; const float* ropes;
     __device__ __forceinline__ void operator()(const f32x4 (&acc)[2][2][4][2], const Unit& u, int wr, int wc, int fr, int fq) const {
         const int row0 = u.pm * BM + wr * 64 + fr; const int pn = u.pn;
         bf16_t* dst; int ld, colt;
         if (pn < 3) { dst = umla; ld = 768; colt = pn * BM; } else { dst = uhg; ld = 2560; colt = (pn - 3) * BM; }
-        const int col0 = colt + wc * 32 + 4 * fq;
+        const int col0 = colt + wc * 32 + 8 * fq;
 #pragma unroll
         for (int ai = 0; ai < 2; ++ai)
 #pragma unroll
             for (int m = 0; m < 4; ++m) { const int row = row0 + ai * HALF + m * 16; const float r = rsqrtf(ss1[row] * (1.0f / 1024.0f) + 1e-6f);
                 float sq0 = 0.f, sq1 = 0.f; f32x4 v[2][2];
 #pragma unroll
-                for (int bj = 0; bj < 2; ++bj)
-#pragma unroll
-                    for (int n = 0; n < 2; ++n) { v[bj][n] = acc[ai][bj][m][n] * r; const f32x4 x = v[bj][n]; const float s = (x[0] * x[0] + x[1] * x[1]) + (x[2] * x[2] + x[3] * x[3]); if (bj == 0) sq0 += s; else sq1 += s;
-                        u32x2 w; w.x = cvt_pk_bf16(x[0], x[1]); w.y = cvt_pk_bf16(x[2], x[3]); *(u32x2*)(dst + (size_t)row * ld + col0 + bj * HALF + n * 16) = w; }
+                for (int bj = 0; bj < 2; ++bj) {
+#pragma unroll
+                    for (int n = 0; n < 2; ++n) { v[bj][n] = acc[ai][bj][m][n] * r; const f32x4 x = v[bj][n]; const float s = (x[0] * x[0] + x[1] * x[1]) + (x[2] * x[2] + x[3] * x[3]); if (bj == 0) sq0 += s; else sq1 += s; }
+                    u32x4 w; w.x = cvt_pk_bf16(v[bj][0][0], v[bj][0][1]); w.y = cvt_pk_bf16(v[bj][0][2], v[bj][0][3]); w.z = cvt_pk_bf16(v[bj][1][0], v[bj][1][1]); w.w = cvt_pk_bf16(v[bj][1][2], v[bj][1][3]);
+                    __builtin_nontemporal_store(w, (u32x4*)(dst + (size_t)row * ld + col0 + bj * HALF)); }
                 if (pn < 3) { float s = (pn == 1) ? sq0 : (sq0 + sq1); s = row_sum4(s); if (fq == 0) atomicAdd((pn == 2 ? sskv : ssq) + row, s); }
                 if (pn == 1 && wc == 0) {
                     const int pos = row_pos(row); const f32x4 cs = *(const f32x4*)(ropec + pos * 16 + 4 * fq), sn = *(const f32x4*)(ropes + pos * 16 + 4 * fq);
@@ -462,9 +465,9 @@
 #pragma unroll
     for (int j = 0; j < 16; ++j) {
       const float z = bf2f((unsigned short)fv[j >> 3][j & 7]); const float x = bf2f((unsigned short)qv[j >> 3][j & 7]);
-      const float lbv = LB[c0 + j]; const float sg = __builtin_amdgcn_rcpf(1.0f + __expf(-z)); const float f = lbv + (1.0f - lbv) * sg;
-      kk[j] = 1.0f - f; qq[j] = (MODE == 3) ? x * __builtin_amdgcn_rcpf(1.0f + __expf(-x)) : 0.f;
-      GB[tau * GS + c0 + j] = __logf(f);
+      const float lbv = LB[c0 + j]; const float sg = __builtin_amdgcn_rcpf(1.0f + __builtin_amdgcn_exp2f(-1.4426950408889634f * z)); const float f = lbv + (1.0f - lbv) * sg;
+      kk[j] = 1.0f - f; qq[j] = (MODE == 3) ? x * __builtin_amdgcn_rcpf(1.0f + __builtin_amdgcn_exp2f(-1.4426950408889634f * x)) : 0.f;
+      GB[tau * GS + c0 + j] = __builtin_amdgcn_logf(f);
     }
     __syncthreads();
     { const int k = tid & 127, seg = tid >> 7; float run = 0.f;
@@ -480,13 +483,13 @@
         for (int e = 0; e < 2; ++e) { const int col = c0 + j + e; const float s0 = SEG[col], s1 = SEG[128 + col], s2 = SEG[256 + col];
           const float off = (segt >= 1 ? s0 : 0.f) + (segt >= 2 ? s1 : 0.f) + (segt >= 3 ? s2 : 0.f);
           g2[e] = GB[tau * GS + col] + off; gl2[e] = GB[63 * GS + col] + ((s0 + s1) + s2); }
-        if (MODE == 3) { const float ea = __expf(g2[0]), eb = __expf(g2[1]);
+        if (MODE == 3) { const float ea = __builtin_amdgcn_exp2f(g2[0]), eb = __builtin_amdgcn_exp2f(g2[1]);
           qh[j >> 1] = cvtpk(qq[j] * ea, qq[j + 1] * eb);
-          kh[j >> 1] = cvtpk(kk[j] * __expf(fminf(-g2[0], 80.f)), kk[j + 1] * __expf(fminf(-g2[1], 80.f))); }
-        const unsigned kt = cvtpk(kk[j] * __expf(gl2[0] - g2[0]), kk[j + 1] * __expf(gl2[1] - g2[1]));
+          kh[j >> 1] = cvtpk(kk[j] * __builtin_amdgcn_exp2f(fminf(-g2[0], 115.f)), kk[j + 1] * __builtin_amdgcn_exp2f(fminf(-g2[1], 115.f))); }
+        const unsigned kt = cvtpk(kk[j] * __builtin_amdgcn_exp2f(gl2[0] - g2[0]), kk[j + 1] * __builtin_amdgcn_exp2f(gl2[1] - g2[1]));
         *(bf16_t*)(KT + SWZ128(c0 + j, 2 * tau)) = (bf16_t)(kt & 0xffffu); *(bf16_t*)(KT + SWZ128(c0 + j + 1, 2 * tau)) = (bf16_t)(kt >> 16);
         *(bf16_t*)(VT + SWZ128(c0 + j, 2 * tau)) = (bf16_t)vv[j >> 3][j & 7]; *(bf16_t*)(VT + SWZ128(c0 + j + 1, 2 * tau)) = (bf16_t)vv[(j + 1) >> 3][(j + 1) & 7];
-        if (tau == 63) { DD[c0 + j] = __expf(gl2[0]); DD[c0 + j + 1] = __expf(gl2[1]); }
+        if (tau == 63) { DD[c0 + j] = __builtin_amdgcn_exp2f(gl2[0]); DD[c0 + j + 1] = __builtin_amdgcn_exp2f(gl2[1]); }
       }
       if (MODE == 3) {
       *(u32x4*)(QH + SWZ256(tau, 2 * c0)) = (u32x4){qh[0], qh[1], qh[2], qh[3]}; *(u32x4*)(QH + SWZ256(tau, 2 * c0 + 16)) = (u32x4){qh[4], qh[5], qh[6], qh[7]};
@@ -646,9 +649,9 @@
   for (int o = 1; o < 64; o <<= 1) v += __shfl_xor(v, o);
   return v;
 }
-__device__ __forceinline__ void prep_item(const float* W, int ld, int col0, const float* fold, bf16_t* WT, int K, int n0, int k0, float* scr, int lane) {
-#pragma unroll 8
-  for (int i = 0; i < 32; ++i) { const int kk = 2 * i + (lane >> 5); float v = 0.f; if (W) { v = W[(size_t)(k0 + kk) * ld + col0 + (lane & 31)]; if (fold) v *= fold[k0 + kk]; } scr[kk * 33 + (lane & 31)] = v; }
+__device__ __forceinline__ void prep_item(const float* W, int ld, int col0, const float* fold, bf16_t* WT, int K, int n0, int k0, float* scr, int lane, bool perm) {
+#pragma unroll 16
+  for (int i = 0; i < 32; ++i) { const int kk = 2 * i + (lane >> 5); float v = 0.f; if (W) { const int p_ = lane & 31; const int cc = perm ? (16 * ((p_ >> 2) & 1) + 4 * (p_ >> 3) + (p_ & 3)) : p_; v = W[(size_t)(k0 + kk) * ld + col0 + cc]; if (fold) v *= fold[k0 + kk]; } scr[kk * 33 + (lane & 31)] = v; }
   asm volatile("s_waitcnt lgkmcnt(0)" ::: "memory");
   const int c = lane & 7;
 #pragma unroll
@@ -680,7 +683,9 @@
   int total = 0;
 #pragma unroll
   for (int j = 0; j < NJ; ++j) total += (jN[j] / 32) * (jK[j] / 64);
-  for (int it = gw; it < total; it += NGW) {
+  const int gwp = blockIdx.x * 4 + (wave & 3), NGWP = gridDim.x * 4;
+  if (wave < 4)
+  for (int it = gwp; it < total; it += NGWP) {
     int r = it, job = 0;
 #pragma unroll
     for (int j = 0; j < NJ; ++j) { const int cnt = (jN[j] / 32) * (jK[j] / 64); if (job == j && r >= cnt) { r -= cnt; job = j + 1; } }
@@ -699,21 +704,28 @@
     else if (job == 5) { W = P.in[17]; ld = 1024; col0 = n0; WT = (bf16_t*)(ws + WS_WO); }
     else if (job == 8) { W = P.in[23]; ld = 1024; col0 = n0; fold = P.in[22]; WT = (bf16_t*)(ws + WS_WPG); }
     else { W = P.in[24]; ld = 1024; col0 = n0; WT = (bf16_t*)(ws + WS_WPP); }
-    prep_item(W, ld, col0, fold, WT, K, n0, k0, scr, lane);
+    prep_item(W, ld, col0, fold, WT, K, n0, k0, scr, lane, job == 2 && n0 == 384);
   }
   float* ss = (float*)(ws + WS_SS); bf16_t* HB = (bf16_t*)(ws + WS_HB); bf16_t* PB = (bf16_t*)(ws + WS_PB);
-  for (int m = gw; m < T_ALL; m += NGW) {
-    const float* xr = (m < T_P) ? P.in[0] + (size_t)m * DM : P.in[1] + (size_t)(m - T_P) * DM;
-    const f32x4* x4 = (const f32x4*)xr + lane; float s = 0.f; f32x4 v[4];
-#pragma unroll
-    for (int j = 0; j < 4; ++j) { v[j] = x4[64 * j]; s += (v[j][0] * v[j][0] + v[j][1] * v[j][1]) + (v[j][2] * v[j][2] + v[j][3] * v[j][3]); }
-    s = wave_sum(s);
-    u32x2* o8 = (u32x2*)(HB + (size_t)m * DM) + lane;
-#pragma unroll
-    for (int j = 0; j < 4; ++j) { u32x2 w; w.x = pk2(v[j][0], v[j][1]); w.y = pk2(v[j][2], v[j][3]); o8[64 * j] = w; }
-    const float* pr = (m < T_P) ? P.in[2] + (size_t)m * PLE : P.in[3] + (size_t)(m - T_P) * PLE;
-    const f32x4 pv = ((const f32x4*)pr)[lane]; u32x2 w; w.x = pk2(pv[0], pv[1]); w.y = pk2(pv[2], pv[3]); ((u32x2*)(PB + (size_t)m * PLE))[lane] = w;
-    if (lane < 7) ss[(size_t)lane * T_ALL + m] = (lane == 0) ? s : 0.f;
+  if (wave >= 4)
+  for (int m0 = gwp; m0 < T_ALL; m0 += 2 * NGWP) {
+    f32x4 v[2][4], pv[2]; bool ok[2];
+#pragma unroll
+    for (int q = 0; q < 2; ++q) { const int m = m0 + q * NGWP; ok[q] = m < T_ALL; const int mm = ok[q] ? m : m0;
+      const float* xr = (mm < T_P) ? P.in[0] + (size_t)mm * DM : P.in[1] + (size_t)(mm - T_P) * DM; const f32x4* x4 = (const f32x4*)xr + lane;
+#pragma unroll
+      for (int j = 0; j < 4; ++j) v[q][j] = x4[64 * j];
+      const float* pr = (mm < T_P) ? P.in[2] + (size_t)mm * PLE : P.in[3] + (size_t)(mm - T_P) * PLE; pv[q] = ((const f32x4*)pr)[lane]; }
+#pragma unroll
+    for (int q = 0; q < 2; ++q) { const int m = m0 + q * NGWP; if (!ok[q]) continue; float s = 0.f;
+#pragma unroll
+      for (int j = 0; j < 4; ++j) s += (v[q][j][0] * v[q][j][0] + v[q][j][1] * v[q][j][1]) + (v[q][j][2] * v[q][j][2] + v[q][j][3] * v[q][j][3]);
+      s = wave_sum(s);
+      u32x2* o8 = (u32x2*)(HB + (size_t)m * DM) + lane;
+#pragma unroll
+      for (int j = 0; j < 4; ++j) { u32x2 w; w.x = pk2(v[q][j][0], v[q][j][1]); w.y = pk2(v[q][j][2], v[q][j][3]); o8[64 * j] = w; }
+      u32x2 w; w.x = pk2(pv[q][0], pv[q][1]); w.y = pk2(pv[q][2], pv[q][3]); ((u32x2*)(PB + (size_t)m * PLE))[lane] = w;
+      if (lane < 7) ss[(size_t)lane * T_ALL + m] = (lane == 0) ? s : 0.f; }
   }
   float* rc = (float*)(ws + WS_ROPEC); float* rs = (float*)(ws + WS_ROPES);
   for (int e = blockIdx.x * 512 + tid; e < S_P * 16; e += gridDim.x * 512) {
@@ -741,7 +753,7 @@
 #pragma unroll
     for (int j = 0; j < 8; j += 2) { float r2[2];
 #pragma unroll
-      for (int e = 0; e < 2; ++e) { const float x = __uint_as_float(((unsigned)(unsigned short)g[j + e]) << 16); const float sl = x * __builtin_amdgcn_rcpf(1.0f + __expf(-x)); r2[e] = ov[j + e] * r * gnv[j + e] * sl; }
+      for (int e = 0; e < 2; ++e) { const float x = __uint_as_float(((unsigned)(unsigned short)g[j + e]) << 16); const float sl = x * __builtin_amdgcn_rcpf(1.0f + __builtin_amdgcn_exp2f(-1.4426950408889634f * x)); r2[e] = ov[j + e] * r * gnv[j + e] * sl; }
       w[j >> 1] = pk2(r2[0], r2[1]); }
     *(u32x4*)(MIX + (size_t)m * 1024 + 512 + 8 * lane) = (u32x4){w[0], w[1], w[2], w[3]};
   }
@@ -751,13 +763,19 @@
   f32x4 g[2][2];
 #pragma unroll
   for (int j = 0; j < 2; ++j) { g[j][0] = *(const f32x4*)(fn + 512 * j + 8 * lane); g[j][1] = *(const f32x4*)(fn + 512 * j + 8 * lane + 4); }
-  for (int m = gw; m < T_ALL; m += NGW) {
-    const float r = rsqrtf(ss4[m] * (1.0f / 1024.0f) + EPS);
-#pragma unroll
-    for (int j = 0; j < 2; ++j) { const u32x4 h = *(const u32x4*)(h4 + (size_t)m * DM + 512 * j + 8 * lane);
-      f32x4 a, b; a[0] = __uint_as_float(h.x << 16); a[1] = __uint_as_float(h.x & 0xffff0000u); a[2] = __uint_as_float(h.y << 16); a[3] = __uint_as_float(h.y & 0xffff0000u);
-      b[0] = __uint_as_float(h.z << 16); b[1] = __uint_as_float(h.z & 0xffff0000u); b[2] = __uint_as_float(h.w << 16); b[3] = __uint_as_float(h.w & 0xffff0000u);
-      float* o = out + (size_t)m * DM + 512 * j + 8 * lane; *(f32x4*)o = a * r * g[j][0]; *(f32x4*)(o + 4) = b * r * g[j][1]; }
+  for (int m0 = gw; m0 < T_ALL; m0 += 2 * NGW) {
+    u32x4 h[2][2]; float r[2]; bool ok[2];
+#pragma unroll
+    for (int q = 0; q < 2; ++q) { const int m = m0 + q * NGW; ok[q] = m < T_ALL; const int mm = ok[q] ? m : m0; r[q] = ss4[mm];
+#pragma unroll
+      for (int j = 0; j < 2; ++j) h[q][j] = *(const u32x4*)(h4 + (size_t)mm * DM + 512 * j + 8 * lane); }
+#pragma unroll
+    for (int q = 0; q < 2; ++q) { const int m = m0 + q * NGW; if (!ok[q]) continue; const float rr = rsqrtf(r[q] * (1.0f / 1024.0f) + EPS);
+#pragma unroll
+      for (int j = 0; j < 2; ++j) { const u32x4 hh = h[q][j];
+        f32x4 a, b; a[0] = __uint_as_float(hh.x << 16); a[1] = __uint_as_float(hh.x & 0xffff0000u); a[2] = __uint_as_float(hh.y << 16); a[3] = __uint_as_float(hh.y & 0xffff0000u);
+        b[0] = __uint_as_float(hh.z << 16); b[1] = __uint_as_float(hh.z & 0xffff0000u); b[2] = __uint_as_float(hh.w << 16); b[3] = __uint_as_float(hh.w & 0xffff0000u);
+        float* o = out + (size_t)m * DM + 512 * j + 8 * lane; *(f32x4*)o = a * rr * g[j][0]; *(f32x4*)(o + 4) = b * rr * g[j][1]; } }
   }
 }
 
@@ -792,7 +810,38 @@
   GSYNC();
   { pg8::EpiBf E{Qb, Qb, 768, 1000, ssq, 1.0f / 384.0f, att::SCALE * 1.4426950408889634f}; run_gemm(l3, UMLA, 768, (const bf16_t*)(ws + WS_WUQ), 384, 768, 384, E); }
   { pg8::EpiBf E{KN, Vb, 512, 2, sskv, 1.0f / 256.0f, 1.0f}; run_gemm(l3, UMLA + 512, 768, (const bf16_t*)(ws + WS_WUKV), 256, 1024, 256, E); }
-  GSYNC();
+  {
+    float* SLOT = (float*)(ws + WS_SLOT); float* DSEG = (float*)(ws + WS_DSEG);
+    for (int u = blockIdx.x; u < 768; u += gridDim.x) {
+      int chainid, seg, nseg;
+      if (u < 256) { chainid = u >> 4; seg = u & 15; nseg = 16; } else { const int u2 = u - 256; chainid = 16 + (u2 >> 2); seg = u2 & 3; nseg = 4; }
+      if (seg == nseg - 1) continue;
+      int rowbase, S, h, dir;
+      if (chainid < 16) { const int b = chainid >> 3; h = (chainid >> 1) & 3; dir = chainid & 1; rowbase = b * S_P; S = S_P; }
+      else { const int c2 = chainid - 16; const int b = c2 >> 3; h = (c2 >> 1) & 3; dir = c2 & 1; rowbase = T_P + b * S_S; S = S_S; }
+      hg::chain<1>(UHG, out, P.in[15], rowbase, S, h, dir, seg * 1024, 16, nullptr, SLOT + (size_t)u * 16384, DSEG + (size_t)u * 128, (char*)lds);
+    }
+  }
+  GSYNC();
+  {
+    float* SLOT = (float*)(ws + WS_SLOT); const float* DSEG = (const float*)(ws + WS_DSEG);
+    int tid_ = threadIdx.x; asm volatile("" : "+v"(tid_));
+    for (int e = blockIdx.x * 512 + tid_; e < 144 * 16384; e += gridDim.x * 512) {
+      const int chainid = e >> 14, el = e & 16383, k = el & 127;
+      int u0, nseg; if (chainid < 16) { u0 = chainid * 16; nseg = 16; } else { u0 = 256 + (chainid - 16) * 4; nseg = 4; }
+      float Sv = 0.f;
+      if (nseg == 16) { float slv[15], dv[15];
+#pragma unroll
+        for (int s = 0; s < 15; ++s) { slv[s] = SLOT[(size_t)(u0 + s) * 16384 + el]; dv[s] = DSEG[(size_t)(u0 + s) * 128 + k]; }
+#pragma unroll
+        for (int s = 0; s < 15; ++s) { Sv = dv[s] * Sv + slv[s]; SLOT[(size_t)(u0 + s) * 16384 + el] = Sv; } }
+      else { float slv[3], dv[3];
+#pragma unroll
+        for (int s = 0; s < 3; ++s) { slv[s] = SLOT[(size_t)(u0 + s) * 16384 + el]; dv[s] = DSEG[(size_t)(u0 + s) * 128 + k]; }
+#pragma unroll
+        for (int s = 0; s < 3; ++s) { Sv = dv[s] * Sv + slv[s]; SLOT[(size_t)(u0 + s) * 16384 + el] = Sv; } }
+    }
+  }
   {
     const int G = gridDim.x, bx = blockIdx.x;
     if (G == 256) {
@@ -816,30 +865,6 @@
   }
   GSYNC();
   {
-    float* SLOT = (float*)(ws + WS_SLOT); float* DSEG = (float*)(ws + WS_DSEG);
-    for (int u = blockIdx.x; u < 768; u += gridDim.x) {
-      int chainid, seg, nseg;
-      if (u < 256) { chainid = u >> 4; seg = u & 15; nseg = 16; } else { const int u2 = u - 256; chainid = 16 + (u2 >> 2); seg = u2 & 3; nseg = 4; }
-      if (seg == nseg - 1) continue;
-      int rowbase, S, h, dir;
-      if (chainid < 16) { const int b = chainid >> 3; h = (chainid >> 1) & 3; dir = chainid & 1; rowbase = b * S_P; S = S_P; }
-      else { const int c2 = chainid - 16; const int b = c2 >> 3; h = (c2 >> 1) & 3; dir = c2 & 1; rowbase = T_P + b * S_S; S = S_S; }
-      hg::chain<1>(UHG, out, P.in[15], rowbase, S, h, dir, seg * 1024, 16, nullptr, SLOT + (size_t)u * 16384, DSEG + (size_t)u * 128, (char*)lds);
-    }
-  }
-  GSYNC();
-  {
-    float* SLOT = (float*)(ws + WS_SLOT); const float* DSEG = (const float*)(ws + WS_DSEG);
-    int tid_ = threadIdx.x; asm volatile("" : "+v"(tid_));
-    for (int e = blockIdx.x * 512 + tid_; e < 144 * 16384; e += gridDim.x * 512) {
-      const int chainid = e >> 14, el = e & 16383, k = el & 127;
-      int u0, nseg; if (chainid < 16) { u0 = chainid * 16; nseg = 16; } else { u0 = 256 + (chainid - 16) * 4; nseg = 4; }
-      float Sv = 0.f;
-      for (int s = 1; s < nseg; ++s) { float* sl = SLOT + (size_t)(u0 + s - 1) * 16384 + el; Sv = DSEG[(size_t)(u0 + s - 1) * 128 + k] * Sv + *sl; *sl = Sv; }
-    }
-  }
-  GSYNC();
-  {
     const float* SLOT = (const float*)(ws + WS_SLOT);
     for (int u = blockIdx.x; u < 768; u += gridDim.x) {
       int chainid, seg;
```

Result: faster. 7.904 ms (-2.2%).
